# Performance work log

Hardware: AMD Instinct MI355X
Metric: run time of the kernel (lower is better)

The kernel has to match this reference:

```python
"""Hybrid streaming-encoder trunk: DEPTH layers, each with parallel head groups (Hymba style).

Every layer computes
  h = h + RMSNorm_post(W_o [DiffAttn | GLA | MultiPool](RMSNorm_pre(h) W_in))
  h = h + RMSNorm_post(W_down( GeGLU( causal_dwconv3( RMSNorm_pre(h) W_up ))))
All token mixers are chunk-causal with CHUNK = 64 frames.

Inputs:  x (BATCH, SEQ, D_MODEL) float32 plus per-layer stacked parameters.
Output:  (BATCH, SEQ, D_MODEL).
"""
import math
import jax, jax.numpy as jnp
from jax import lax
import numpy as np

D_MODEL = 4096
BATCH = 2
SEQ = 4096
DEPTH = 2

CHUNK = 64
Q_BLOCK = 128
EPS = 1e-6
A_HEADS = 8
A_DH = 128
A_WIDTH = A_HEADS * 2 * A_DH
B_HEADS = 4
B_DK = 128
B_DV = 256
B_WIDTH = B_HEADS * B_DV
GATE_RANK = 16
GATE_TAU = 16.0
POOL_WINDOWS = (2, 4, 8, 16)
N_POOL = len(POOL_WINDOWS)
POOL_CH = 256
C_WIDTH = N_POOL * POOL_CH
MIX_WIDTH = A_WIDTH + B_WIDTH + C_WIDTH
IN_SIZES = (A_WIDTH, A_WIDTH, A_WIDTH,
            B_HEADS * B_DK, B_HEADS * B_DK,
            B_WIDTH, B_WIDTH,
            GATE_RANK,
            C_WIDTH)
IN_COLS = int(sum(IN_SIZES))
IN_SPLITS = [int(s) for s in np.cumsum(IN_SIZES)[:-1]]
D_FF = 11008
CONV_K = 3


def rmsnorm(x, g):
    xf = x.astype(jnp.float32)
    y = xf * lax.rsqrt(jnp.mean(xf * xf, axis=-1, keepdims=True) + EPS)
    return (y * g.astype(jnp.float32)).astype(x.dtype)


def alibi_slopes(n_heads):
    return 2.0 ** (-8.0 * jnp.arange(1, n_heads + 1, dtype=jnp.float32) / n_heads)


def diff_attention(q, k, v, lam):
    """q, k: (B,S,H,2,DH); v: (B,S,H,2*DH); lam scalar. Block-causal chunk mask + ALiBi."""
    B, S, H = q.shape[0], q.shape[1], q.shape[2]
    E = v.shape[-1]
    scale = 1.0 / math.sqrt(A_DH)
    slopes = alibi_slopes(H)
    kpos = jnp.arange(S)
    kchunk = kpos // CHUNK
    k1, k2 = k[..., 0, :], k[..., 1, :]

    def block(i):
        start = i * Q_BLOCK
        qb = lax.dynamic_slice_in_dim(q, start, Q_BLOCK, axis=1)
        qpos = start + jnp.arange(Q_BLOCK)
        allowed = kchunk[None, :] <= (qpos // CHUNK)[:, None]
        dist = jnp.abs(qpos[:, None] - kpos[None, :]).astype(jnp.float32)
        bias = jnp.where(allowed[None], -slopes[:, None, None] * dist[None], -jnp.inf)

        def probs(qh, kh):
            s = jnp.einsum('bqhd,bkhd->bhqk', qh, kh).astype(jnp.float32) * scale + bias
            return jax.nn.softmax(s, axis=-1)

        attn = probs(qb[..., 0, :], k1) - lam * probs(qb[..., 1, :], k2)
        return jnp.einsum('bhqk,bkhe->bqhe', attn.astype(v.dtype), v)

    out = lax.map(block, jnp.arange(S // Q_BLOCK))
    return out.transpose(1, 0, 2, 3, 4).reshape(B, S, H, E)


def gla(q, k, v, log_a):
    """Chunked gated linear attention. q,k,log_a: (B,S,H,DK); v: (B,S,H,DV). Causal per frame."""
    dtype = v.dtype
    B, S, H, DK = q.shape
    DV = v.shape[-1]
    nc = S // CHUNK

    def to_chunks(t):
        return t.astype(jnp.float32).reshape(B, nc, CHUNK, H, t.shape[-1]).transpose(1, 0, 3, 2, 4)

    causal = jnp.tril(jnp.ones((CHUNK, CHUNK), dtype=bool))

    def step(state, inp):
        qc, kc, vc, gc = inp
        b = jnp.cumsum(gc, axis=2)
        diff = b[:, :, :, None, :] - b[:, :, None, :, :]
        decay = jnp.exp(jnp.where(causal[None, None, :, :, None], diff, -jnp.inf))
        a = jnp.einsum('bhtd,bhsd,bhtsd->bhts', qc, kc, decay)
        o = jnp.einsum('bhts,bhse->bhte', a, vc) + jnp.einsum('bhtd,bhde->bhte', qc * jnp.exp(b), state)
        b_last = b[:, :, -1:, :]
        new_state = jnp.exp(b_last[:, :, 0, :])[..., None] * state + \
            jnp.einsum('bhsd,bhse->bhde', kc * jnp.exp(b_last - b), vc)
        return new_state, o

    init = jnp.zeros((B, H, DK, DV), jnp.float32)
    _, o = lax.scan(step, init, (to_chunks(q), to_chunks(k), to_chunks(v), to_chunks(log_a)))
    return o.transpose(1, 0, 3, 2, 4).reshape(B, S, H, DV).astype(dtype)


def pool_mixer(u, w_pool, scale):
    """u (B,S,C_WIDTH): per group trailing mean over window w minus the token, group linear, channel scale."""
    B, S, _ = u.shape
    uf = u.astype(jnp.float32).reshape(B, S, N_POOL, POOL_CH)
    cs = jnp.concatenate([jnp.zeros((B, 1, N_POOL, POOL_CH), jnp.float32),
                          jnp.cumsum(uf, axis=1)], axis=1)
    hi = jnp.arange(1, S + 1)
    outs = []
    for g, w in enumerate(POOL_WINDOWS):
        lo = jnp.maximum(hi - w, 0)
        cnt = (hi - lo).astype(jnp.float32)
        win_sum = cs[:, 1:, g, :] - jnp.take(cs[:, :, g, :], lo, axis=1)
        outs.append(win_sum / cnt[None, :, None] - uf[:, :, g, :])
    d = jnp.stack(outs, axis=2).astype(u.dtype)
    y = jnp.einsum('bsgc,gcd->bsgd', d, w_pool).reshape(B, S, C_WIDTH)
    return y * scale


def causal_dwconv(z, w, b):
    """z (B,S,C), w (CONV_K,C), b (C): left-padded depthwise conv over positions."""
    S = z.shape[1]
    zp = jnp.pad(z, ((0, 0), (CONV_K - 1, 0), (0, 0)))
    y = b
    for t in range(CONV_K):
        y = y + zp[:, t:t + S] * w[t]
    return y


def setup_inputs(seed: int = 0) -> dict:
    key = jax.random.key(seed)
    ks = jax.random.split(key, 24)
    f32 = jnp.float32
    nrm = lambda k, shape, s: jax.random.normal(k, shape, f32) * s
    gain = lambda k, shape: 1.0 + 0.02 * jax.random.normal(k, shape, f32)
    L = DEPTH
    return {
        "x": nrm(ks[0], (BATCH, SEQ, D_MODEL), 1.0),
        "w_in": nrm(ks[1], (L, D_MODEL, IN_COLS), D_MODEL ** -0.5),
        "w_gate_lr2": nrm(ks[2], (L, GATE_RANK, B_HEADS * B_DK), GATE_RANK ** -0.5),
        "b_gate": nrm(ks[3], (L, B_HEADS * B_DK), 0.1),
        "lam_q1": nrm(ks[4], (L, A_DH), 0.1),
        "lam_k1": nrm(ks[5], (L, A_DH), 0.1),
        "lam_q2": nrm(ks[6], (L, A_DH), 0.1),
        "lam_k2": nrm(ks[7], (L, A_DH), 0.1),
        "g_subln": gain(ks[8], (L, 2 * A_DH)),
        "g_gla": gain(ks[9], (L, B_WIDTH)),
        "w_pool": nrm(ks[10], (L, N_POOL, POOL_CH, POOL_CH), POOL_CH ** -0.5),
        "pool_scale": gain(ks[11], (L, C_WIDTH)),
        "w_o": nrm(ks[12], (L, MIX_WIDTH, D_MODEL), MIX_WIDTH ** -0.5),
        "w_up": nrm(ks[13], (L, D_MODEL, 2 * D_FF), D_MODEL ** -0.5),
        "w_conv": nrm(ks[14], (L, CONV_K, 2 * D_FF), CONV_K ** -0.5),
        "b_conv": nrm(ks[15], (L, 2 * D_FF), 0.01),
        "w_down": nrm(ks[16], (L, D_FF, D_MODEL), D_FF ** -0.5),
        "g_pre_mix": gain(ks[17], (L, D_MODEL)),
        "g_post_mix": gain(ks[18], (L, D_MODEL)),
        "g_pre_ffn": gain(ks[19], (L, D_MODEL)),
        "g_post_ffn": gain(ks[20], (L, D_MODEL)),
    }


def reference(x, w_in, w_gate_lr2, b_gate, lam_q1, lam_k1, lam_q2, lam_k2, g_subln, g_gla,
              w_pool, pool_scale, w_o, w_up, w_conv, b_conv, w_down,
              g_pre_mix, g_post_mix, g_pre_ffn, g_post_ffn):
    B, S, _ = x.shape
    h = x
    for l in range(DEPTH):
        hn = rmsnorm(h, g_pre_mix[l])
        u = hn @ w_in[l]
        qa, ka, va, qb, kb, vb, gb, zlr, uc = jnp.split(u, IN_SPLITS, axis=-1)

        lam_init = 0.8 - 0.6 * math.exp(-0.3 * l)
        lam = (jnp.exp(jnp.sum(lam_q1[l].astype(jnp.float32) * lam_k1[l].astype(jnp.float32)))
               - jnp.exp(jnp.sum(lam_q2[l].astype(jnp.float32) * lam_k2[l].astype(jnp.float32)))
               + lam_init)
        oa = diff_attention(qa.reshape(B, S, A_HEADS, 2, A_DH),
                            ka.reshape(B, S, A_HEADS, 2, A_DH),
                            va.reshape(B, S, A_HEADS, 2 * A_DH), lam)
        oa = (rmsnorm(oa, g_subln[l]) * (1.0 - lam_init)).reshape(B, S, A_WIDTH)

        log_a = jax.nn.log_sigmoid(
            (zlr @ w_gate_lr2[l] + b_gate[l]).astype(jnp.float32)) / GATE_TAU
        ob = gla(qb.reshape(B, S, B_HEADS, B_DK) * (B_DK ** -0.5),
                 kb.reshape(B, S, B_HEADS, B_DK),
                 vb.reshape(B, S, B_HEADS, B_DV),
                 log_a.reshape(B, S, B_HEADS, B_DK))
        ob = rmsnorm(ob, g_gla[l].reshape(B_HEADS, B_DV)).reshape(B, S, B_WIDTH) * jax.nn.silu(gb)

        oc = pool_mixer(uc, w_pool[l], pool_scale[l])

        mix = jnp.concatenate([oa, ob, oc], axis=-1) @ w_o[l]
        h = h + rmsnorm(mix, g_post_mix[l])

        hn = rmsnorm(h, g_pre_ffn[l])
        z = causal_dwconv(hn @ w_up[l], w_conv[l], b_conv[l])
        gate, val = jnp.split(z, 2, axis=-1)
        f = (jax.nn.gelu(gate, approximate=True) * val) @ w_down[l]
        h = h + rmsnorm(f, g_post_ffn[l])
    return h
```

## Files before the change

### kernel.hip

```cpp
#ifndef MK_ONE_LAUNCH
#define MK_ONE_LAUNCH 1
#endif
#ifndef MK_DOUBLE_PHASE
#define MK_DOUBLE_PHASE (-1)
#endif
#include <hip/hip_runtime.h>
#include <stdint.h>
#include <stdio.h>

typedef unsigned short bf16_t;
typedef short bf16x8 __attribute__((ext_vector_type(8)));
typedef float f32x4 __attribute__((ext_vector_type(4)));
typedef float f32x16 __attribute__((ext_vector_type(16)));

constexpr int D = 4096, SEQ = 4096, M = 8192, DEPTH = 2;
constexpr int NIN = 10256, DFF = 11008, NUP = 22016;
constexpr int UNW = 7168, UTW = 3072;
constexpr float EPS = 1e-6f;
constexpr int UN_QA = 0, UN_KA = 2048, UN_QB = 4096, UN_KB = 4608, UN_GB = 5120, UN_UC = 6144;
constexpr int SRC_QA = 0, SRC_KA = 2048, SRC_VA = 4096, SRC_QB = 6144, SRC_KB = 6656, SRC_VB = 7168, SRC_GB = 8192, SRC_ZLR = 9216, SRC_UC = 9232;

constexpr size_t MiB = 1u << 20;
constexpr size_t WS_CTL = 0;
constexpr size_t WS_W0 = 1 * MiB;
constexpr size_t OFF_WN = 0, OFF_WT = 56 * MiB, OFF_WO = 80 * MiB, OFF_WUP = 112 * MiB, OFF_WDN = 284 * MiB, OFF_WP = 370 * MiB, W_LAYER = 371 * MiB;
constexpr size_t WS_HN = WS_W0 + 2 * W_LAYER;
constexpr size_t WS_UN = WS_HN + 64 * MiB;
constexpr size_t WS_UT = WS_UN + 112 * MiB;
constexpr size_t WS_ZLR = WS_UT + 48 * MiB;
constexpr size_t WS_MIX = WS_ZLR + 1 * MiB;
constexpr size_t WS_Y = WS_MIX + 64 * MiB;
constexpr size_t WS_Z = WS_Y + 128 * MiB;
constexpr size_t WS_F = WS_Z + 344 * MiB;
constexpr size_t WS_DP = WS_F + 172 * MiB;
constexpr size_t WS_END = WS_DP + 16 * MiB;

__device__ __forceinline__ bf16_t f2bf(float f) { unsigned u = __float_as_uint(f); u += 0x7fffu + ((u >> 16) & 1u); return (bf16_t)(u >> 16); }
__device__ __forceinline__ float bf2f(bf16_t b) { return __uint_as_float(((unsigned)b) << 16); }
__device__ __forceinline__ float wave_sum(float v) {
#pragma unroll
    for (int o = 1; o < 64; o <<= 1) v += __shfl_xor(v, o);
    return v;
}
__device__ __forceinline__ float wave_max(float v) {
#pragma unroll
    for (int o = 1; o < 64; o <<= 1) v = fmaxf(v, __shfl_xor(v, o));
    return v;
}

__global__ void k_cvt_t(const float* __restrict__ W, int ldw, int c0, bf16_t* __restrict__ Wt, int K, int r0) {
    __shared__ float t[64][65];
    const int nb = blockIdx.x, kb = blockIdx.y, tx = threadIdx.x & 63, ty = threadIdx.x >> 6;
    for (int i = ty; i < 64; i += 4) t[i][tx] = W[(size_t)(kb * 64 + i) * ldw + c0 + nb * 64 + tx];
    __syncthreads();
    for (int i = ty; i < 64; i += 4) Wt[(size_t)(r0 + nb * 64 + i) * K + kb * 64 + tx] = f2bf(t[tx][i]);
}

template <int OUTF32>
__global__ __launch_bounds__(256) void k_gemm(const bf16_t* __restrict__ A, int lda, const bf16_t* __restrict__ Bt, int ldb, void* C, int ldc, int K, const float* cscale) {
    const int wid = threadIdx.x >> 6, lane = threadIdx.x & 63, r = lane & 31, h = lane >> 5;
    const int m0 = blockIdx.y * 128 + (wid >> 1) * 64, n0 = blockIdx.x * 128 + (wid & 1) * 64;
    f32x16 acc[2][2];
#pragma unroll
    for (int i = 0; i < 2; ++i)
#pragma unroll
        for (int j = 0; j < 2; ++j)
#pragma unroll
            for (int e = 0; e < 16; ++e) acc[i][j][e] = 0.f;
    const bf16_t* a0 = A + (size_t)(m0 + r) * lda + 8 * h;
    const bf16_t* a1 = a0 + (size_t)32 * lda;
    const bf16_t* b0 = Bt + (size_t)(n0 + r) * ldb + 8 * h;
    const bf16_t* b1 = b0 + (size_t)32 * ldb;
    for (int k = 0; k < K; k += 16) {
        const bf16x8 fa0 = *(const bf16x8*)(a0 + k), fa1 = *(const bf16x8*)(a1 + k), fb0 = *(const bf16x8*)(b0 + k), fb1 = *(const bf16x8*)(b1 + k);
        acc[0][0] = __builtin_amdgcn_mfma_f32_32x32x16_bf16(fa0, fb0, acc[0][0], 0, 0, 0);
        acc[0][1] = __builtin_amdgcn_mfma_f32_32x32x16_bf16(fa0, fb1, acc[0][1], 0, 0, 0);
        acc[1][0] = __builtin_amdgcn_mfma_f32_32x32x16_bf16(fa1, fb0, acc[1][0], 0, 0, 0);
        acc[1][1] = __builtin_amdgcn_mfma_f32_32x32x16_bf16(fa1, fb1, acc[1][1], 0, 0, 0);
    }
#pragma unroll
    for (int i = 0; i < 2; ++i)
#pragma unroll
        for (int j = 0; j < 2; ++j)
#pragma unroll
            for (int e = 0; e < 16; ++e) {
                const int row = m0 + 32 * i + (e & 3) + 8 * (e >> 2) + 4 * h, col = n0 + 32 * j + r;
                float v = acc[i][j][e];
                if (OUTF32) ((float*)C)[(size_t)row * ldc + col] = v;
                else { if (cscale) v *= cscale[col]; ((bf16_t*)C)[(size_t)row * ldc + col] = f2bf(v); }
            }
}

__global__ __launch_bounds__(256) void k_norm(const float* X, float* H, const float* Y, const float* gpost, const float* gnext, bf16_t* HN) {
    const int row = blockIdx.x * 4 + (threadIdx.x >> 6), lane = threadIdx.x & 63;
    f32x4 hv[16];
    const f32x4* src = (const f32x4*)((X ? X : H) + (size_t)row * D) + lane;
#pragma unroll
    for (int j = 0; j < 16; ++j) hv[j] = src[64 * j];
    if (Y) {
        const f32x4* yp = (const f32x4*)(Y + (size_t)row * D) + lane;
        f32x4 yv[16]; float s = 0.f;
#pragma unroll
        for (int j = 0; j < 16; ++j) { yv[j] = yp[64 * j]; s += yv[j].x * yv[j].x + yv[j].y * yv[j].y + yv[j].z * yv[j].z + yv[j].w * yv[j].w; }
        const float rs = rsqrtf(wave_sum(s) * (1.f / D) + EPS);
#pragma unroll
        for (int j = 0; j < 16; ++j) { const f32x4 g = ((const f32x4*)gpost)[lane + 64 * j]; hv[j] += yv[j] * rs * g; }
    }
    if (X || Y) {
        f32x4* hp = (f32x4*)(H + (size_t)row * D) + lane;
#pragma unroll
        for (int j = 0; j < 16; ++j) hp[64 * j] = hv[j];
    }
    if (gnext) {
        float s = 0.f;
#pragma unroll
        for (int j = 0; j < 16; ++j) s += hv[j].x * hv[j].x + hv[j].y * hv[j].y + hv[j].z * hv[j].z + hv[j].w * hv[j].w;
        const float rs = rsqrtf(wave_sum(s) * (1.f / D) + EPS);
        uint2* op = (uint2*)(HN + (size_t)row * D) + lane;
#pragma unroll
        for (int j = 0; j < 16; ++j) { const f32x4 g = ((const f32x4*)gnext)[lane + 64 * j]; const f32x4 v = hv[j] * rs * g;
            uint2 o; o.x = (unsigned)f2bf(v.x) | ((unsigned)f2bf(v.y) << 16); o.y = (unsigned)f2bf(v.z) | ((unsigned)f2bf(v.w) << 16); op[64 * j] = o; }
    }
}

__global__ __launch_bounds__(256) void k_zlr(const bf16_t* HN, const float* w_in, float* ZLR) {
    const int row = blockIdx.x * 4 + (threadIdx.x >> 6), lane = threadIdx.x & 63;
    float acc[16];
#pragma unroll
    for (int j = 0; j < 16; ++j) acc[j] = 0.f;
    for (int k = lane; k < D; k += 64) {
        const float a = bf2f(HN[(size_t)row * D + k]);
        const f32x4* w = (const f32x4*)(w_in + (size_t)k * NIN + SRC_ZLR);
#pragma unroll
        for (int q = 0; q < 4; ++q) { const f32x4 wv = w[q]; acc[4 * q] += a * wv.x; acc[4 * q + 1] += a * wv.y; acc[4 * q + 2] += a * wv.z; acc[4 * q + 3] += a * wv.w; }
    }
#pragma unroll
    for (int j = 0; j < 16; ++j) acc[j] = wave_sum(acc[j]);
    if (lane == 0) {
#pragma unroll
        for (int j = 0; j < 16; ++j) ZLR[(size_t)row * 16 + j] = acc[j];
    }
}

__device__ __forceinline__ float lam_of(const float* q1, const float* k1, const float* q2, const float* k2, int lane, float lam_init) {
    float s1 = q1[lane] * k1[lane] + q1[lane + 64] * k1[lane + 64], s2 = q2[lane] * k2[lane] + q2[lane + 64] * k2[lane + 64];
    s1 = wave_sum(s1); s2 = wave_sum(s2);
    return expf(s1) - expf(s2) + lam_init;
}

__global__ __launch_bounds__(64) void k_attn_naive(const bf16_t* UN, const bf16_t* UT, bf16_t* MIX, const float* lq1, const float* lk1, const float* lq2, const float* lk2, const float* gsub, float lam_init) {
    __shared__ float sc[2][SEQ];
    __shared__ float qv[2][128];
    const int lane = threadIdx.x, q = blockIdx.x % SEQ, h = (blockIdx.x / SEQ) % 8, b = blockIdx.x / (SEQ * 8);
    const float lam = lam_of(lq1, lk1, lq2, lk2, lane, lam_init);
    const size_t tok = (size_t)b * SEQ + q;
    for (int i = lane; i < 256; i += 64) qv[i >> 7][i & 127] = bf2f(UN[tok * UNW + UN_QA + h * 256 + i]);
    __syncthreads();
    const int nk = (q / 64 + 1) * 64;
    const float slope = exp2f(-(float)(h + 1)), scale = 0.08838834764831845f;
    float mx[2] = {-INFINITY, -INFINITY};
    for (int j = lane; j < nk; j += 64) {
        const bf16_t* kp = UN + ((size_t)b * SEQ + j) * UNW + UN_KA + h * 256;
#pragma unroll
        for (int mp = 0; mp < 2; ++mp) {
            float d = 0.f;
            for (int c = 0; c < 128; c += 8) { const bf16x8 kv = *(const bf16x8*)(kp + mp * 128 + c);
#pragma unroll
                for (int e = 0; e < 8; ++e) d += qv[mp][c + e] * bf2f((bf16_t)kv[e]); }
            const float s = d * scale - slope * fabsf((float)(q - j));
            sc[mp][j] = s; mx[mp] = fmaxf(mx[mp], s);
        }
    }
    float l[2] = {0.f, 0.f};
#pragma unroll
    for (int mp = 0; mp < 2; ++mp) { mx[mp] = wave_max(mx[mp]); }
    for (int j = lane; j < nk; j += 64) {
#pragma unroll
        for (int mp = 0; mp < 2; ++mp) { const float p = expf(sc[mp][j] - mx[mp]); sc[mp][j] = p; l[mp] += p; }
    }
#pragma unroll
    for (int mp = 0; mp < 2; ++mp) l[mp] = wave_sum(l[mp]);
    const float i1 = 1.f / l[0], i2 = lam / l[1];
    for (int j = lane; j < nk; j += 64) sc[0][j] = sc[0][j] * i1 - sc[1][j] * i2;
    __syncthreads();
    float o[4] = {0.f, 0.f, 0.f, 0.f};
    for (int j = 0; j < nk; j += 8) {
#pragma unroll
        for (int i = 0; i < 4; ++i) {
            const bf16x8 vv = *(const bf16x8*)(UT + (size_t)(h * 256 + lane * 4 + i) * M + (size_t)b * SEQ + j);
#pragma unroll
            for (int e = 0; e < 8; ++e) o[i] += sc[0][j + e] * bf2f((bf16_t)vv[e]);
        }
    }
    float ss = o[0] * o[0] + o[1] * o[1] + o[2] * o[2] + o[3] * o[3];
    const float rs = rsqrtf(wave_sum(ss) * (1.f / 256.f) + EPS) * (1.f - lam_init);
#pragma unroll
    for (int i = 0; i < 4; ++i) MIX[tok * D + h * 256 + lane * 4 + i] = f2bf(o[i] * rs * gsub[lane * 4 + i]);
}

__global__ __launch_bounds__(256) void k_gla_naive(const bf16_t* UN, const bf16_t* UT, const float* ZLR, const float* w2, const float* bg, const float* ggla, bf16_t* MIX) {
    __shared__ float sa[128], sk[128], sq[128], red[4];
    const int e = threadIdx.x, h = blockIdx.x & 3, b = blockIdx.x >> 2;
    float S[128];
#pragma unroll
    for (int d = 0; d < 128; ++d) S[d] = 0.f;
    for (int t = 0; t < SEQ; ++t) {
        const size_t tok = (size_t)b * SEQ + t;
        if (e < 128) {
            float x = bg[h * 128 + e];
#pragma unroll
            for (int r = 0; r < 16; ++r) x += ZLR[tok * 16 + r] * w2[r * 512 + h * 128 + e];
            const float ls = fminf(x, 0.f) - log1pf(expf(-fabsf(x)));
            sa[e] = expf(ls * (1.f / 16.f));
            sk[e] = bf2f(UN[tok * UNW + UN_KB + h * 128 + e]);
            sq[e] = bf2f(UN[tok * UNW + UN_QB + h * 128 + e]) * 0.08838834764831845f;
        }
        __syncthreads();
        const float v = bf2f(UT[(size_t)(2048 + h * 256 + e) * M + tok]);
        float o = 0.f;
#pragma unroll
        for (int d = 0; d < 128; ++d) { S[d] = sa[d] * S[d] + sk[d] * v; o += sq[d] * S[d]; }
        const float ws = wave_sum(o * o);
        if ((e & 63) == 0) red[e >> 6] = ws;
        __syncthreads();
        const float ms = (red[0] + red[1] + red[2] + red[3]) * (1.f / 256.f);
        const float g = bf2f(UN[tok * UNW + UN_GB + h * 256 + e]);
        const float out = o * rsqrtf(ms + EPS) * ggla[h * 256 + e] * (g / (1.f + expf(-g)));
        MIX[tok * D + 2048 + h * 256 + e] = f2bf(out);
    }
}

__global__ void k_pool_d(const bf16_t* UN, bf16_t* DP) {
    const int idx = blockIdx.x * 256 + threadIdx.x, c = idx & 1023, tok = idx >> 10, t = tok & (SEQ - 1), g = c >> 8, w = 2 << g;
    const int lo = (t + 1 - w) > 0 ? (t + 1 - w) : 0;
    float s = 0.f;
    for (int j = lo; j <= t; ++j) s += bf2f(UN[(size_t)(tok - t + j) * UNW + UN_UC + c]);
    DP[(size_t)tok * 1024 + c] = f2bf(s / (float)(t + 1 - lo) - bf2f(UN[(size_t)tok * UNW + UN_UC + c]));
}

__device__ __forceinline__ float gelu_tanh(float x) { const float u = 0.7978845608028654f * (x + 0.044715f * x * x * x); return 0.5f * x * (1.f + tanhf(u)); }
__global__ void k_convglu(const bf16_t* Z, const float* wc, const float* bc, bf16_t* F) {
    const size_t idx = (size_t)blockIdx.x * 256 + threadIdx.x; const int c = (int)(idx % DFF); const size_t tok = idx / DFF; const int t = (int)(tok & (SEQ - 1));
    float gte = bc[c], val = bc[c + DFF];
#pragma unroll
    for (int j = 0; j < 3; ++j) { const int tt = t - 2 + j; if (tt >= 0) { const size_t r = (tok - 2 + j) * (size_t)NUP;
        gte += wc[j * NUP + c] * bf2f(Z[r + c]); val += wc[j * NUP + c + DFF] * bf2f(Z[r + c + DFF]); } }
    F[tok * DFF + c] = f2bf(gelu_tanh(gte) * val);
}


#define LAS __attribute__((address_space(3)))
#define GAS __attribute__((address_space(1)))
typedef unsigned u32x4 __attribute__((ext_vector_type(4)));
typedef unsigned u32x2 __attribute__((ext_vector_type(2)));
typedef float f32x2 __attribute__((ext_vector_type(2)));
typedef GAS unsigned gu32;
#define RLX_AGENT __ATOMIC_RELAXED, __HIP_MEMORY_SCOPE_AGENT
constexpr size_t WS_ZB = WS_DP;
constexpr size_t OFF_WZ = 370 * MiB + 512 * 1024;
constexpr int RING_BYTES = 141312, LDSCTL_OFF = RING_BYTES, MISC_OFF = LDSCTL_OFF + 320, LDS_BYTES = 147456;
constexpr int CW_BAR = 4096, CW_KMAX = 8192, CW_QUEUE = 12288;
constexpr size_t CTL_ZERO_BYTES = 64 * 1024;

__device__ __forceinline__ unsigned cvt_pk_bf16(float lo, float hi) { unsigned r; asm volatile("v_cvt_pk_bf16_f32 %0, %1, %2" : "=v"(r) : "v"(lo), "v"(hi)); return r; }

#define XB_TMO      128
#define XB_XCNT(j)  (256  + 64 * (j))
#define XB_XSUB(j)  (1280 + 64 * (j))
#define XB_XGEN(j)  (2304 + 64 * (j))
#define XB_TOP      3328
#define XB_TOPGEN   3392
#define XCD_BAR_WORDS 3456
#define XB_SPIN_CAP (1u << 18)
__device__ __forceinline__ unsigned xb_ld(unsigned* p)              { return __hip_atomic_load(p, __ATOMIC_RELAXED, __HIP_MEMORY_SCOPE_AGENT); }
__device__ __forceinline__ unsigned xb_add(unsigned* p, unsigned v) { return __hip_atomic_fetch_add(p, v, __ATOMIC_RELAXED, __HIP_MEMORY_SCOPE_AGENT); }
__device__ __forceinline__ unsigned xb_xcc_id() { return (unsigned)__builtin_amdgcn_s_getreg((3 << 11) | 20) & 0xFu; }
#define XB_SPIN(cond, bar) do { unsigned _sp = 0; while (cond) { __builtin_amdgcn_s_sleep(1); \
    if ((++_sp & 255u) == 0u) { if (xb_ld(&(bar)[XB_TMO])) break; if (_sp > XB_SPIN_CAP) { atomicAdd(&(bar)[XB_TMO], 1u); break; } } } } while (0)
struct XcdBarrier { unsigned* bar; unsigned x; volatile LAS unsigned* st; };
__device__ __forceinline__ XcdBarrier xcd_barrier_post(unsigned* bar, volatile LAS unsigned* st) {
    XcdBarrier b; b.bar = bar; b.x = xb_xcc_id(); b.st = st;
    if (threadIdx.x == 0) (void)xb_add(&bar[XB_XCNT(b.x)], 1u);
    return b;
}
__device__ __forceinline__ void xcd_barrier_complete(unsigned* bar, unsigned x, unsigned& nloc, unsigned& nx) {
    const unsigned G = gridDim.x * gridDim.y * gridDim.z;
    unsigned sum, cnt, mine, sp = 0u;
    for (;;) {
        sum = 0u; cnt = 0u; mine = 0u;
#pragma unroll
        for (unsigned j = 0; j < 16; ++j) { const unsigned c = xb_ld(&bar[XB_XCNT(j)]); sum += c; cnt += (c > 0u) ? 1u : 0u; mine = (j == x) ? c : mine; }
        if (sum == G) break;
        __builtin_amdgcn_s_sleep(1);
        if ((++sp & 255u) == 0u) { if (xb_ld(&bar[XB_TMO])) break; if (sp > XB_SPIN_CAP) { atomicAdd(&bar[XB_TMO], 1u); break; } }
    }
    nloc = mine > 0u ? mine : 1u; nx = cnt > 0u ? cnt : 1u;
}
__device__ __forceinline__ void xcd_barrier(const XcdBarrier& b) {
    asm volatile("s_waitcnt vmcnt(0)" ::: "memory");
    __syncthreads();
    if (threadIdx.x == 0) {
        unsigned* bar = b.bar;
        __builtin_amdgcn_s_waitcnt(0);
        unsigned nloc = b.st[0], nx = b.st[1];
        if (nloc == 0u) { xcd_barrier_complete(bar, b.x, nloc, nx); b.st[0] = nloc; b.st[1] = nx; }
        const unsigned old = xb_add(&bar[XB_XSUB(b.x)], 1u);
        const unsigned gen = old / nloc;
        if (old + 1u == (gen + 1u) * nloc) {
            __builtin_amdgcn_fence(__ATOMIC_RELEASE, "agent");
            asm volatile("s_waitcnt vmcnt(0)" ::: "memory");
            const unsigned og = xb_add(&bar[XB_TOP], 1u);
            const unsigned tg = og / nx;
            if (og + 1u == (tg + 1u) * nx) xb_add(&bar[XB_TOPGEN], 1u);
            else XB_SPIN(xb_ld(&bar[XB_TOPGEN]) == tg, bar);
            __builtin_amdgcn_fence(__ATOMIC_ACQUIRE, "agent");
            xb_add(&bar[XB_XGEN(b.x)], 1u);
            asm volatile("s_waitcnt vmcnt(0)" ::: "memory");
        } else {
            XB_SPIN(xb_ld(&bar[XB_XGEN(b.x)]) == gen, bar);
            __builtin_amdgcn_fence(__ATOMIC_ACQUIRE, "agent");
            asm volatile("s_waitcnt vmcnt(0)" ::: "memory");
        }
    }
    __syncthreads();
}

namespace pg8 {
constexpr int BM = 256, BK = 64, HALF = 128, HTB = HALF * BK * 2, STAGE_BYTES = 8 * HTB, NXCD = 8, WGM = 8;
__host__ __device__ __forceinline__ int lds_byte(int r, int c) { const int st = (r >> 4) * 2 + (c >> 5), rr = r & 15, cc = c & 31, ob = rr * 64 + cc * 2; return st * 1024 + (ob ^ (((ob >> 9) & 1) << 5)); }
__host__ __device__ __forceinline__ void stage_rc(int b, int& R, int& C) { const int st = b / 1024, sb = b % 1024, swz = sb ^ (((sb >> 9) & 1) << 5); R = (st >> 1) * 16 + swz / 64; C = (st & 1) * 32 + (swz % 64) / 2; }
__host__ __device__ __forceinline__ int perm32(int rho) { const int n = rho >> 4, i = rho & 15; return 8 * (i >> 2) + 4 * n + (i & 3); }

struct Unit { int pm, pn, kind; };
struct Gemm { const bf16_t* A[2]; const bf16_t* Bt[2]; int lda, ldb, K; };

__device__ __forceinline__ void tile_of(int wgid, int nM, int nN, int& pm, int& pn) {
    const int nwg = nM * nN; { const int q = nwg / NXCD, r = nwg % NXCD, xcd = wgid % NXCD, off = wgid / NXCD; wgid = (xcd < r ? xcd * (q + 1) : r * (q + 1) + (xcd - r) * q) + off; }
    const int nig = WGM * nN, gid = wgid / nig, fm = gid * WGM, gsz = (nM - fm) < WGM ? (nM - fm) : WGM;
    pm = fm + ((wgid % nig) % gsz); pn = (wgid % nig) / gsz;
}
struct Order2 {
    int nM0, nN0, nM1, nN1, G, c;
    __device__ __forceinline__ bool next(int i, Unit& u) const {
        const int L = i * G + c, n0 = nM0 * nN0;
        if (L < n0) { u.kind = 0; tile_of(L, nM0, nN0, u.pm, u.pn); return true; }
        if (L < n0 + nM1 * nN1) { u.kind = 1; tile_of(L - n0, nM1, nN1, u.pm, u.pn); return true; }
        return false;
    }
    __device__ __forceinline__ void a_ready(const Unit&) const {}
    __device__ __forceinline__ void done(const Unit&) const {}
};

struct EpiBf16 {
    static constexpr bool PERM = true;
    bf16_t* O[2]; int ldc[2];
    __device__ __forceinline__ void operator()(const f32x4 (&acc)[2][2][4][2], const Unit& u, int wr, int wc, int fr, int fq) const {
        const int row0 = u.pm * BM + wr * 64 + fr, col0 = u.pn * BM + wc * 32 + 8 * fq;
        bf16_t* base = u.kind ? O[1] : O[0]; const int ld = u.kind ? ldc[1] : ldc[0];
#pragma unroll
        for (int ai = 0; ai < 2; ++ai)
#pragma unroll
            for (int m = 0; m < 4; ++m) { bf16_t* rowp = base + (size_t)(row0 + ai * HALF + m * 16) * ld + col0;
#pragma unroll
                for (int bj = 0; bj < 2; ++bj) { const f32x4 v0 = acc[ai][bj][m][0], v1 = acc[ai][bj][m][1];
                    u32x4 w; w.x = cvt_pk_bf16(v0[0], v0[1]); w.y = cvt_pk_bf16(v0[2], v0[3]); w.z = cvt_pk_bf16(v1[0], v1[1]); w.w = cvt_pk_bf16(v1[2], v1[3]);
                    *(u32x4*)(rowp + bj * HALF) = w; } }
    }
};
struct EpiF32 {
    static constexpr bool PERM = false;
    float* C; int ldc;
    __device__ __forceinline__ void operator()(const f32x4 (&acc)[2][2][4][2], const Unit& u, int wr, int wc, int fr, int fq) const {
        const int row0 = u.pm * BM + wr * 64 + fr, col0 = u.pn * BM + wc * 32 + 4 * fq;
#pragma unroll
        for (int ai = 0; ai < 2; ++ai)
#pragma unroll
            for (int m = 0; m < 4; ++m) { float* rowp = C + (size_t)(row0 + ai * HALF + m * 16) * ldc + col0;
#pragma unroll
                for (int bj = 0; bj < 2; ++bj)
#pragma unroll
                    for (int n = 0; n < 2; ++n) *(f32x4*)(rowp + bj * HALF + n * 16) = acc[ai][bj][m][n]; }
    }
};


__device__ __forceinline__ float dpp_ror1(float x) { return __int_as_float(__builtin_amdgcn_update_dpp(0, __float_as_int(x), 0x121, 0xf, 0xf, false)); }
__device__ __forceinline__ float dpp_ror2(float x) { return __int_as_float(__builtin_amdgcn_update_dpp(0, __float_as_int(x), 0x122, 0xf, 0xf, false)); }
__device__ __forceinline__ float gelu_tanh_e(float x) { const float u = 1.5957691216057308f * (x + 0.044715f * x * x * x); return x * __builtin_amdgcn_rcpf(1.f + __expf(-u)); }
struct EpiConvGlu {
    static constexpr bool PERM = true;
    bf16_t* F; float* ZB; const float* wcv; const float* bcv; LAS unsigned char* halo;
    __device__ __forceinline__ void operator()(const f32x4 (&acc)[2][2][4][2], const Unit& u, int wr, int wc, int fr, int fq) const {
        const int colt = wc * 32 + 8 * fq, ch = u.pn * 128 + colt;
        LAS float* HL = (LAS float*)halo;
        if (fr >= 14) {
#pragma unroll
            for (int ai = 0; ai < 2; ++ai) { const int blk = 2 * ai + wr;
#pragma unroll
                for (int bj = 0; bj < 2; ++bj)
#pragma unroll
                    for (int n = 0; n < 2; ++n) { const f32x4 v = acc[ai][bj][3][n];
                        if (blk < 3) *(LAS f32x4*)(HL + ((blk + 1) * 2 + (fr - 14)) * 256 + bj * 128 + colt + 4 * n) = v;
                        else *(f32x4*)(ZB + ((size_t)u.pm * 4 + 2 + (fr - 14)) * NUP + bj * DFF + ch + 4 * n) = v; } }
        }
        if (wr == 0 && fr < 2) {
#pragma unroll
            for (int bj = 0; bj < 2; ++bj)
#pragma unroll
                for (int n = 0; n < 2; ++n) *(f32x4*)(ZB + ((size_t)u.pm * 4 + fr) * NUP + bj * DFF + ch + 4 * n) = acc[0][bj][0][n];
        }
        asm volatile("s_waitcnt lgkmcnt(0)" ::: "memory"); __builtin_amdgcn_s_barrier(); asm volatile("" ::: "memory");
#pragma unroll
        for (int n = 0; n < 2; ++n) {
            float wg[3][4], wv[3][4], bg[4], bv[4];
#pragma unroll
            for (int j = 0; j < 3; ++j) { const f32x4 a = *(const f32x4*)(wcv + (size_t)j * NUP + ch + 4 * n), b = *(const f32x4*)(wcv + (size_t)j * NUP + DFF + ch + 4 * n);
#pragma unroll
                for (int e = 0; e < 4; ++e) { wg[j][e] = a[e]; wv[j][e] = b[e]; } }
            { const f32x4 a = *(const f32x4*)(bcv + ch + 4 * n), b = *(const f32x4*)(bcv + DFF + ch + 4 * n);
#pragma unroll
              for (int e = 0; e < 4; ++e) { bg[e] = a[e]; bv[e] = b[e]; } }
#pragma unroll
            for (int ai = 0; ai < 2; ++ai) { const int blk = 2 * ai + wr;
                f32x4 pg = (f32x4){0.f, 0.f, 0.f, 0.f}, pv = (f32x4){0.f, 0.f, 0.f, 0.f};
                if (blk > 0 && fr >= 14) { pg = *(const LAS f32x4*)(HL + (blk * 2 + (fr - 14)) * 256 + colt + 4 * n); pv = *(const LAS f32x4*)(HL + (blk * 2 + (fr - 14)) * 256 + 128 + colt + 4 * n); }
#pragma unroll
                for (int m = 0; m < 4; ++m) { float o[4];
#pragma unroll
                    for (int j = 0; j < 4; ++j) {
                        const float g0 = acc[ai][0][m][n][j], v0 = acc[ai][1][m][n][j];
                        const float g1 = dpp_ror1(fr == 15 ? pg[j] : g0), g2 = dpp_ror2(fr >= 14 ? pg[j] : g0);
                        const float v1 = dpp_ror1(fr == 15 ? pv[j] : v0), v2 = dpp_ror2(fr >= 14 ? pv[j] : v0);
                        const float gt = bg[j] + wg[0][j] * g2 + wg[1][j] * g1 + wg[2][j] * g0, vl = bv[j] + wv[0][j] * v2 + wv[1][j] * v1 + wv[2][j] * v0;
                        o[j] = gelu_tanh_e(gt) * vl; }
                    u32x2 w; w.x = cvt_pk_bf16(o[0], o[1]); w.y = cvt_pk_bf16(o[2], o[3]);
                    *(u32x2*)(F + (size_t)(u.pm * BM + ai * HALF + wr * 64 + m * 16 + fr) * DFF + ch + 4 * n) = w;
                    pg = acc[ai][0][m][n]; pv = acc[ai][1][m][n]; }
            }
        }
    }
};

template <class Epi, class Sched, bool ALIGN_EPI, bool SP2>
__device__ __forceinline__ void gemm_phase(LAS unsigned char* lds, const Gemm g, const Sched& S, const Epi& E) {
    int tid = threadIdx.x; asm volatile("" : "+v"(tid));
    const int wid = __builtin_amdgcn_readfirstlane(tid >> 6), lane = tid & 63, wr = wid >> 2, wc = wid & 3, fr = lane & 15, fq = lane >> 4;
    const int K = g.K, nt = K / BK;
    unsigned voffA[2], voffB[2];
#pragma unroll
    for (int i = 0; i < 2; ++i) { int R, C; stage_rc(tid * 16 + i * 8192, R, C); const int Rb = Epi::PERM ? ((R & ~31) + perm32(R & 31)) : R;
        voffA[i] = (unsigned)(R * g.lda + C) * 2u; voffB[i] = (unsigned)(Rb * g.ldb + C) * 2u; }
    const size_t kstep = (size_t)(BK * 2);
    const size_t hstepA = (size_t)HALF * g.lda * 2, hstepB = (size_t)HALF * g.ldb * 2;
    const size_t tstepA = 2 * hstepA, tstepB = 2 * hstepB;
    const unsigned ldsw = (unsigned)wid * 1024u;
    const int aoff = lds_byte(wr * 64 + fr, fq * 8), boff = lds_byte(wc * 32 + fr, fq * 8);
#define PG8_SA(b, h) (((b) * 2 + (h)) * HTB)
#define PG8_SB(b, h) ((4 + (b) * 2 + (h)) * HTB)
#define PG8_STAGE(bufoff, gbase, voff) do { _Pragma("unroll") for (int _i = 0; _i < 2; ++_i) \
        __builtin_amdgcn_global_load_lds((const unsigned*)((const char*)(gbase) + (voff)[_i]), (LAS unsigned*)(lds + (bufoff) + ldsw + _i * 8192), 16, 0, 0); } while (0)
#define PG8_LDA(dst, b, h) do { _Pragma("unroll") for (int m = 0; m < 4; ++m) _Pragma("unroll") for (int k = 0; k < 2; ++k) dst[m][k] = *(const LAS bf16x8*)(lds + PG8_SA(b, h) + aoff + m * 2048 + k * 1024); } while (0)
#define PG8_LDB(dst, b, h) do { _Pragma("unroll") for (int n = 0; n < 2; ++n) _Pragma("unroll") for (int k = 0; k < 2; ++k) dst[n][k] = *(const LAS bf16x8*)(lds + PG8_SB(b, h) + boff + n * 2048 + k * 1024); } while (0)
#define PG8_MMA(ai, bj, At, Bt) do { __builtin_amdgcn_s_setprio(1); _Pragma("unroll") for (int m = 0; m < 4; ++m) _Pragma("unroll") for (int n = 0; n < 2; ++n) _Pragma("unroll") for (int k = 0; k < 2; ++k) \
        acc[ai][bj][m][n] = __builtin_amdgcn_mfma_f32_16x16x32_bf16(Bt[n][k], At[m][k], acc[ai][bj][m][n], 0, 0, 0); __builtin_amdgcn_s_setprio(0); } while (0)
#define PG8_WAIT_V(n) asm volatile("s_waitcnt vmcnt(" #n ")" ::: "memory")
#define PG8_WAIT_L(n) asm volatile("s_waitcnt lgkmcnt(" #n ")" ::: "memory")
#define PG8_BAR __builtin_amdgcn_s_barrier()
#define PG8_SCHED __builtin_amdgcn_sched_barrier(0)
    Unit cur, nxt; int ui = 0;
    if (!S.next(0, cur)) return;
    f32x4 acc[2][2][4][2];
#pragma unroll
    for (int a = 0; a < 2; ++a)
#pragma unroll
        for (int b = 0; b < 2; ++b)
#pragma unroll
            for (int m = 0; m < 4; ++m)
#pragma unroll
                for (int n = 0; n < 2; ++n) acc[a][b][m][n] = (f32x4){0.f, 0.f, 0.f, 0.f};
    bf16x8 At[4][2], B0[2][2], B1[2][2];
    const char* cA = (const char*)(cur.kind ? g.A[1] : g.A[0]) + (size_t)cur.pm * tstepA; const char* cB = (const char*)(cur.kind ? g.Bt[1] : g.Bt[0]) + (size_t)cur.pn * tstepB;
    S.a_ready(cur);
    if constexpr (SP2) {
        PG8_STAGE(PG8_SB(0, 0), cB, voffB); PG8_STAGE(PG8_SB(0, 1), cB + hstepB, voffB); PG8_STAGE(PG8_SA(0, 0), cA, voffA); PG8_STAGE(PG8_SA(0, 1), cA + hstepA, voffA);
        if (wr == 1) PG8_BAR;
        PG8_WAIT_V(2); PG8_BAR;
        PG8_STAGE(PG8_SB(1, 0), cB + kstep, voffB); PG8_STAGE(PG8_SA(1, 0), cA + kstep, voffA); PG8_STAGE(PG8_SB(1, 1), cB + hstepB + kstep, voffB);
        PG8_WAIT_V(6); PG8_BAR;
    } else {
        PG8_STAGE(PG8_SB(0, 0), cB, voffB); PG8_STAGE(PG8_SA(0, 0), cA, voffA); PG8_STAGE(PG8_SB(0, 1), cB + hstepB, voffB); PG8_STAGE(PG8_SA(0, 1), cA + hstepA, voffA);
        if (wr == 1) PG8_BAR;
        PG8_WAIT_V(4); PG8_BAR;
        PG8_STAGE(PG8_SB(1, 0), cB + kstep, voffB); PG8_STAGE(PG8_SA(1, 0), cA + kstep, voffA); PG8_STAGE(PG8_SB(1, 1), cB + hstepB + kstep, voffB);
        PG8_WAIT_V(6); PG8_BAR;
    }
    for (;;) {
        const bool has_next = S.next(ui + 1, nxt);
        const char* nA = has_next ? (const char*)(nxt.kind ? g.A[1] : g.A[0]) + (size_t)nxt.pm * tstepA : cA; const char* nB = has_next ? (const char*)(nxt.kind ? g.Bt[1] : g.Bt[0]) + (size_t)nxt.pn * tstepB : cB;
        for (int t = 0; t < nt; t += 2) {
            const bool last = (t == nt - 2);
            const char* a1 = cA + (size_t)(t + 1) * kstep;
            const char* a2 = last ? nA : cA + (size_t)(t + 2) * kstep; const char* b2 = last ? nB : cB + (size_t)(t + 2) * kstep;
            const char* a3 = a2 + kstep; const char* b3 = b2 + kstep;
            if (last && has_next) S.a_ready(nxt);
            if constexpr (SP2) {
            PG8_LDB(B0, 0, 0); PG8_LDB(B1, 0, 1); PG8_SCHED; PG8_LDA(At, 0, 0); PG8_STAGE(PG8_SA(1, 1), a1 + hstepA, voffA);
            PG8_WAIT_V(8); PG8_WAIT_L(0); PG8_BAR; PG8_MMA(0, 0, At, B0); PG8_MMA(0, 1, At, B1); PG8_BAR; PG8_SCHED;
            PG8_LDA(At, 0, 1); PG8_STAGE(PG8_SB(0, 0), b2, voffB); PG8_STAGE(PG8_SB(0, 1), b2 + hstepB, voffB); PG8_STAGE(PG8_SA(0, 0), a2, voffA);
            PG8_WAIT_V(8); PG8_WAIT_L(0); PG8_BAR; PG8_MMA(1, 0, At, B0); PG8_MMA(1, 1, At, B1); PG8_BAR; PG8_SCHED;
            PG8_LDB(B0, 1, 0); PG8_LDB(B1, 1, 1); PG8_SCHED; PG8_LDA(At, 1, 0); PG8_STAGE(PG8_SA(0, 1), a2 + hstepA, voffA);
            PG8_WAIT_V(8); PG8_WAIT_L(0); PG8_BAR; PG8_MMA(0, 0, At, B0); PG8_MMA(0, 1, At, B1); PG8_BAR; PG8_SCHED;
            PG8_LDA(At, 1, 1); PG8_STAGE(PG8_SB(1, 0), b3, voffB); PG8_STAGE(PG8_SB(1, 1), b3 + hstepB, voffB); PG8_STAGE(PG8_SA(1, 0), a3, voffA);
            PG8_WAIT_V(8); PG8_WAIT_L(0); PG8_BAR; PG8_MMA(1, 0, At, B0); PG8_MMA(1, 1, At, B1); PG8_BAR; PG8_SCHED;
            } else {
            PG8_LDB(B0, 0, 0); PG8_SCHED; PG8_LDA(At, 0, 0); PG8_STAGE(PG8_SA(1, 1), a1 + hstepA, voffA);
            PG8_WAIT_L(8); PG8_BAR; PG8_WAIT_L(0); PG8_MMA(0, 0, At, B0); PG8_BAR; PG8_SCHED;
            PG8_LDB(B1, 0, 1); PG8_STAGE(PG8_SB(0, 0), b2, voffB);
            PG8_BAR; PG8_WAIT_L(0); PG8_MMA(0, 1, At, B1); PG8_BAR;
            PG8_LDA(At, 0, 1); PG8_STAGE(PG8_SA(0, 0), a2, voffA);
            PG8_BAR; PG8_WAIT_L(0); PG8_MMA(1, 0, At, B0); PG8_BAR; PG8_SCHED;
            PG8_STAGE(PG8_SB(0, 1), b2 + hstepB, voffB);
            PG8_WAIT_V(6); PG8_BAR; PG8_MMA(1, 1, At, B1); PG8_BAR;
            PG8_LDB(B0, 1, 0); PG8_SCHED; PG8_LDA(At, 1, 0); PG8_STAGE(PG8_SA(0, 1), a2 + hstepA, voffA);
            PG8_WAIT_L(8); PG8_BAR; PG8_WAIT_L(0); PG8_MMA(0, 0, At, B0); PG8_BAR; PG8_SCHED;
            PG8_LDB(B1, 1, 1); PG8_STAGE(PG8_SB(1, 0), b3, voffB);
            PG8_BAR; PG8_WAIT_L(0); PG8_MMA(0, 1, At, B1); PG8_BAR;
            PG8_LDA(At, 1, 1); PG8_STAGE(PG8_SA(1, 0), a3, voffA);
            PG8_BAR; PG8_WAIT_L(0); PG8_MMA(1, 0, At, B0); PG8_BAR; PG8_SCHED;
            PG8_STAGE(PG8_SB(1, 1), b3 + hstepB, voffB);
            PG8_WAIT_V(6); PG8_BAR; PG8_MMA(1, 1, At, B1); PG8_BAR;
            }
        }
        if constexpr (ALIGN_EPI) { if (wr == 0) PG8_BAR; }
        E(acc, cur, wr, wc, fr, fq); S.done(cur);
        if (!has_next) break;
#pragma unroll
        for (int a = 0; a < 2; ++a)
#pragma unroll
            for (int b = 0; b < 2; ++b)
#pragma unroll
                for (int m = 0; m < 4; ++m)
#pragma unroll
                    for (int n = 0; n < 2; ++n) acc[a][b][m][n] = (f32x4){0.f, 0.f, 0.f, 0.f};
        cur = nxt; cA = nA; cB = nB; ++ui;
        if constexpr (ALIGN_EPI) { if (wr == 1) PG8_BAR; }
    }
    PG8_WAIT_V(0);
    if constexpr (!ALIGN_EPI) { if (wr == 0) PG8_BAR; }
    PG8_BAR;
#undef PG8_SA
#undef PG8_SB
#undef PG8_STAGE
#undef PG8_LDA
#undef PG8_LDB
#undef PG8_MMA
#undef PG8_WAIT_V
#undef PG8_WAIT_L
#undef PG8_BAR
#undef PG8_SCHED
}
}
#ifndef PG8_SP2
#define PG8_SP2 true
#endif
#ifndef PG8_ALIGN
#define PG8_ALIGN true
#endif

constexpr size_t WS_GLA = WS_Z;
constexpr size_t GLA_LT = 0, GLA_OI = 64 * MiB, GLA_ST = 96 * MiB, GLA_QT = 128 * MiB, GLA_DEC = 136 * MiB;
__device__ __forceinline__ int crow(int i, int hh) { return (i & 3) + 8 * (i >> 2) + 4 * hh; }
#define MFMA32(a, b, c) __builtin_amdgcn_mfma_f32_32x32x16_bf16((a), (b), (c), 0, 0, 0)
#define WG_BAR() do { asm volatile("s_waitcnt vmcnt(0) lgkmcnt(0)" ::: "memory"); __builtin_amdgcn_s_barrier(); asm volatile("" ::: "memory"); } while (0)

__device__ __forceinline__ f32x16 mma_lds(const LAS bf16_t* A, int pa, const LAS bf16_t* B, int pb, int K, f32x16 acc, int r, int hh) {
    const LAS bf16_t* ap = A + r * pa + 8 * hh; const LAS bf16_t* bp = B + r * pb + 8 * hh;
    for (int k = 0; k < K; k += 16) acc = MFMA32(*(const LAS bf16x8*)(ap + k), *(const LAS bf16x8*)(bp + k), acc);
    return acc;
}

namespace att {
constexpr float LOG2E = 1.4426950408889634f, C1 = 0.08838834764831845f * LOG2E, THRL = 8.f;
constexpr int KP = 528, VP = 144, VBYTES = 256 * VP, KBYTES = 64 * KP, ABUF = VBYTES + KBYTES, XP = 1040;
__device__ __forceinline__ void stage_tile(LAS unsigned char* buf, const char* kt, const char* vt, int wave, int lane) {
    asm volatile("" : "+v"(lane));
#pragma unroll
    for (int i = 0; i < 5; ++i) { const int iv = wave + 8 * i; if (iv < 36) { const unsigned q = iv * 64 + lane, row = q / 9u, cp = q - 9u * row, cc = cp < 8u ? cp : 7u;
        __builtin_amdgcn_global_load_lds((const GAS unsigned*)(vt + (row * (unsigned)(M * 2) + cc * 16u)), (LAS unsigned*)(buf + iv * 1024), 16, 0, 0); } }
#pragma unroll
    for (int i = 0; i < 5; ++i) { const int ik = wave + 8 * i; if (ik < 33) { const unsigned q = ik * 64 + lane, row = q / 33u, cp = q - 33u * row, cc = cp < 32u ? cp : 31u;
        __builtin_amdgcn_global_load_lds((const GAS unsigned*)(kt + (row * (unsigned)(UNW * 2) + cc * 16u)), (LAS unsigned*)(buf + VBYTES + ik * 1024), 16, 0, 0); } }
}
constexpr float TSKIP = 64.f;
__device__ __forceinline__ void unit(LAS unsigned char* lds, const bf16_t* UN, const bf16_t* UT, bf16_t* MIX, const unsigned* KMAX, int b, int h, int qb, float lam, const float* gsub, float post_scale, int wave, int lane) {
    const int mp = wave >> 2, wq = wave & 3, r = lane & 31, hh = lane >> 5;
    const int q0 = qb * 128 + wq * 32, qpos = q0 + r, cw = q0 >> 6;
    const float C2 = __uint_as_float((unsigned)(127 - (h + 1)) << 23) * LOG2E;
    const char* kt = (const char*)(UN + (size_t)(b * SEQ) * UNW + UN_KA + h * 256);
    const char* vt = (const char*)(UT + (size_t)(h * 256) * M + (size_t)b * SEQ);
    bf16x8 qf[8];
    { const bf16_t* qp = UN + (size_t)(b * SEQ + qpos) * UNW + UN_QA + h * 256 + mp * 128 + 8 * hh;
#pragma unroll
      for (int kk = 0; kk < 8; ++kk) qf[kk] = *(const bf16x8*)(qp + 16 * kk); }
    unsigned long long mask;
    { float qs = 0.f;
#pragma unroll
      for (int kk = 0; kk < 8; ++kk)
#pragma unroll
          for (int e = 0; e < 8; ++e) { const float x = bf2f((bf16_t)qf[kk][e]); qs += x * x; }
      { auto rr = __builtin_amdgcn_permlane32_swap(__float_as_uint(qs), __float_as_uint(qs), false, false); qs = __uint_as_float(rr[0]) + __uint_as_float(rr[1]); }
#pragma unroll
      for (int o = 1; o < 32; o <<= 1) qs = fmaxf(qs, __shfl_xor(qs, o));
      const float qn = sqrtf(qs) * 1.001f;
      const float km = __uint_as_float(__hip_atomic_load(KMAX + ((b * 8 + h) * 2 + mp) * 64 + lane, __ATOMIC_RELAXED, __HIP_MEMORY_SCOPE_AGENT)) * 1.001f;
      const float kcw = __uint_as_float(__builtin_amdgcn_readlane(__float_as_uint(km), cw));
      const int md = q0 - (64 * lane + 63);
      const bool need = (lane <= cw) && (C1 * qn * (km + kcw) - C2 * (float)(md > 0 ? md : 0) >= -TSKIP);
      mask = __ballot(need); }
    volatile LAS unsigned long long* masks = (volatile LAS unsigned long long*)(lds + LDSCTL_OFF + 512);
    if (lane == 0) masks[wave] = mask;
    f32x16 O[8];
#pragma unroll
    for (int eb = 0; eb < 8; ++eb)
#pragma unroll
        for (int i = 0; i < 16; ++i) O[eb][i] = 0.f;
    float m_ref = -INFINITY, l_acc = 0.f;
    WG_BAR();
    unsigned long long rem = 0ull;
#pragma unroll
    for (int w = 0; w < 8; ++w) { const unsigned long long mw = masks[w]; rem |= ((unsigned long long)__builtin_amdgcn_readfirstlane((unsigned)(mw >> 32)) << 32) | (unsigned long long)__builtin_amdgcn_readfirstlane((unsigned)mw); }
    int j = __builtin_ctzll(rem); rem &= rem - 1ull;
    stage_tile(lds, kt + (size_t)j * 64 * UNW * 2, vt + (size_t)j * 128, wave, lane);
    const int kbase = VBYTES + r * KP + mp * 256 + hh * 16, vbase = r * VP + hh * 16;
    for (int it = 0;; ++it) {
        WG_BAR();
        LAS unsigned char* buf = lds + (it & 1) * ABUF;
        const int jn = rem ? __builtin_ctzll(rem) : -1;
        if (jn >= 0) { rem &= rem - 1ull; stage_tile(lds + ((it + 1) & 1) * ABUF, kt + (size_t)jn * 64 * UNW * 2, vt + (size_t)jn * 128, wave, lane); }
        if ((mask >> j) & 1ull) {
            const LAS unsigned char* kp = buf + kbase; const LAS unsigned char* vp = buf + vbase;
#pragma unroll
            for (int hf = 0; hf < 2; ++hf) {
                f32x16 p0;
#pragma unroll
                for (int i = 0; i < 16; ++i) p0[i] = 0.f;
#pragma unroll
                for (int kk = 0; kk < 8; ++kk) p0 = MFMA32(*(const LAS bf16x8*)(kp + hf * 32 * KP + kk * 32), qf[kk], p0);
                const float base0 = (float)(qpos - 64 * j - 32 * hf - 4 * hh);
                float pmax = -INFINITY;
#pragma unroll
                for (int i = 0; i < 16; ++i) { const float off = (float)((i & 3) + 8 * (i >> 2));
                    p0[i] = fmaf(p0[i], C1, -C2 * fabsf(base0 - off)); pmax = fmaxf(pmax, p0[i]); }
                { auto rr = __builtin_amdgcn_permlane32_swap(__float_as_uint(pmax), __float_as_uint(pmax), false, false); pmax = fmaxf(__uint_as_float(rr[0]), __uint_as_float(rr[1])); }
                if (!__all(pmax - m_ref <= THRL)) {
                    const float mn = fmaxf(m_ref, pmax), alpha = __builtin_amdgcn_exp2f(m_ref - mn); m_ref = mn; l_acc *= alpha;
#pragma unroll
                    for (int eb = 0; eb < 8; ++eb)
#pragma unroll
                        for (int i = 0; i < 16; ++i) O[eb][i] *= alpha;
                }
                float ps = 0.f;
#pragma unroll
                for (int i = 0; i < 16; ++i) { p0[i] = __builtin_amdgcn_exp2f(p0[i] - m_ref); ps += p0[i]; }
                l_acc += ps;
                bf16x8 pf[2];
#define PK4(P, BASE, OUT) do { const unsigned a0 = cvt_pk_bf16(P[BASE + 0], P[BASE + 1]), a1 = cvt_pk_bf16(P[BASE + 2], P[BASE + 3]); \
    const unsigned b0 = cvt_pk_bf16(P[BASE + 4], P[BASE + 5]), b1 = cvt_pk_bf16(P[BASE + 6], P[BASE + 7]); \
    auto r0 = __builtin_amdgcn_permlane32_swap(a0, b0, false, false); auto r1 = __builtin_amdgcn_permlane32_swap(a1, b1, false, false); \
    u32x4 w = {r0[0], r1[0], r0[1], r1[1]}; OUT = *reinterpret_cast<bf16x8*>(&w); } while (0)
                PK4(p0, 0, pf[0]); PK4(p0, 8, pf[1]);
#undef PK4
#define LDV(EB, S2) (*(const LAS bf16x8*)(vp + (EB) * 32 * VP + (4 * hf + 2 * (S2)) * 16))
                { bf16x8 va[4] = {LDV(0, 0), LDV(0, 1), LDV(1, 0), LDV(1, 1)};
#pragma unroll
                  for (int eb = 0; eb < 8; eb += 2) { bf16x8 vn[4];
                      if (eb < 6) { vn[0] = LDV(eb + 2, 0); vn[1] = LDV(eb + 2, 1); vn[2] = LDV(eb + 3, 0); vn[3] = LDV(eb + 3, 1); }
                      O[eb] = MFMA32(va[0], pf[0], O[eb]); O[eb + 1] = MFMA32(va[2], pf[0], O[eb + 1]); O[eb] = MFMA32(va[1], pf[1], O[eb]); O[eb + 1] = MFMA32(va[3], pf[1], O[eb + 1]);
                      __builtin_amdgcn_sched_barrier(0);
                      if (eb < 6) { va[0] = vn[0]; va[1] = vn[1]; va[2] = vn[2]; va[3] = vn[3]; } } }
#undef LDV
            }
        }
        if (jn < 0) break;
        j = jn;
    }
    { auto rr = __builtin_amdgcn_permlane32_swap(__float_as_uint(l_acc), __float_as_uint(l_acc), false, false); l_acc = __uint_as_float(rr[0]) + __uint_as_float(rr[1]); }
    WG_BAR();
    LAS unsigned char* xp = lds + (wq * 32 + r) * XP + hh * 16;
    if (mp == 1) {
        const float inv = lam / l_acc;
#pragma unroll
        for (int eb = 0; eb < 8; ++eb)
#pragma unroll
            for (int g4 = 0; g4 < 4; ++g4) { const f32x4 v = {O[eb][4 * g4] * inv, O[eb][4 * g4 + 1] * inv, O[eb][4 * g4 + 2] * inv, O[eb][4 * g4 + 3] * inv};
                *(LAS f32x4*)(xp + (8 * eb + 2 * g4) * 16) = v; }
    }
    WG_BAR();
    if (mp == 0) {
        const float inv = 1.f / l_acc; float ss = 0.f;
#pragma unroll
        for (int eb = 0; eb < 8; ++eb) {
#pragma unroll
            for (int g4 = 0; g4 < 4; ++g4) { const f32x4 x = *(const LAS f32x4*)(xp + (8 * eb + 2 * g4) * 16);
#pragma unroll
                for (int e = 0; e < 4; ++e) { const float v = O[eb][4 * g4 + e] * inv - x[e]; O[eb][4 * g4 + e] = v; ss += v * v; } }
            asm volatile("" ::: "memory"); }
        { auto rr = __builtin_amdgcn_permlane32_swap(__float_as_uint(ss), __float_as_uint(ss), false, false); ss = __uint_as_float(rr[0]) + __uint_as_float(rr[1]); }
        const float rs = rsqrtf(ss * (1.f / 256.f) + EPS) * post_scale;
        bf16_t* op = MIX + (size_t)(b * SEQ + qpos) * D + h * 256 + 4 * hh; const float* gp = gsub + 4 * hh;
#pragma unroll
        for (int eb = 0; eb < 8; ++eb) {
#pragma unroll
            for (int g4 = 0; g4 < 4; ++g4) { const int e0 = 32 * eb + 8 * g4; const f32x4 g = *(const f32x4*)(gp + e0);
                u32x2 w; w.x = cvt_pk_bf16(O[eb][4 * g4] * rs * g[0], O[eb][4 * g4 + 1] * rs * g[1]); w.y = cvt_pk_bf16(O[eb][4 * g4 + 2] * rs * g[2], O[eb][4 * g4 + 3] * rs * g[3]);
                *(u32x2*)(op + e0) = w; }
            asm volatile("" ::: "memory"); }
    }
    WG_BAR();
}
}

namespace gla {
constexpr int O_LA = 0, O_ZL = 32768, O_QT = 36864, O_KT = 54272, O_KHT = 71680, O_VT = 90112, O_AM = 0;
constexpr int PQ = 136, PS = 72;
__device__ __forceinline__ void g1_unit(LAS unsigned char* lds, const bf16_t* UN, const bf16_t* UT, const float* ZLR, const float* w2, const float* bgate, unsigned char* gs, int u, int tid, int wave, int lane) {
    const int c = u & 63, h = (u >> 6) & 3, b = u >> 8; const size_t tok0 = (size_t)b * SEQ + c * 64;
    LAS float* LA = (LAS float*)(lds + O_LA); LAS float* ZL = (LAS float*)(lds + O_ZL);
    LAS bf16_t* QT = (LAS bf16_t*)(lds + O_QT); LAS bf16_t* KT = (LAS bf16_t*)(lds + O_KT); LAS bf16_t* KHT = (LAS bf16_t*)(lds + O_KHT); LAS bf16_t* VT = (LAS bf16_t*)(lds + O_VT); LAS bf16_t* AM = (LAS bf16_t*)(lds + O_AM);
    if (tid < 256) *(LAS f32x4*)(ZL + tid * 4) = *(const f32x4*)(ZLR + tok0 * 16 + tid * 4);
#pragma unroll
    for (int i = 0; i < 4; ++i) { const int id = tid + 512 * i, row = id >> 3, ch = id & 7;
        *(LAS u32x4*)(VT + row * PS + ch * 8) = *(const u32x4*)(UT + (size_t)(2048 + h * 256 + row) * M + tok0 + ch * 8); }
    WG_BAR();
    const int d = tid & 127, qd = tid >> 7;
    float bt[16];
    { float w[16];
#pragma unroll
      for (int rr = 0; rr < 16; ++rr) w[rr] = w2[rr * 512 + h * 128 + d];
      const float bias = bgate[h * 128 + d]; float run = 0.f;
#pragma unroll
      for (int i = 0; i < 16; ++i) { const int t = qd * 16 + i; float x = bias;
#pragma unroll
          for (int rr = 0; rr < 16; ++rr) x += ZL[t * 16 + rr] * w[rr];
          const float ls = fminf(x, 0.f) - log1pf(__expf(-fabsf(x)));
          run += ls * (1.f / 16.f); bt[i] = run; }
      WG_BAR();
      ZL[qd * 128 + d] = run; }
    WG_BAR();
    float off = 0.f, btot = 0.f;
#pragma unroll
    for (int q = 0; q < 4; ++q) { const float p = ZL[q * 128 + d]; btot += p; if (q < qd) off += p; }
    bf16_t* QTg = (bf16_t*)(gs + GLA_QT) + (size_t)u * 64 * 128;
#pragma unroll
    for (int i = 0; i < 16; ++i) { const int t = qd * 16 + i; const float bb = bt[i] + off;
        const float qv = bf2f(UN[(tok0 + t) * UNW + UN_QB + h * 128 + d]) * 0.08838834764831845f, kv = bf2f(UN[(tok0 + t) * UNW + UN_KB + h * 128 + d]);
        const bf16_t qt = f2bf(qv * __expf(bb));
        QT[t * PQ + d] = qt; QTg[t * 128 + d] = qt; KT[t * PQ + d] = f2bf(kv * __expf(-bb)); KHT[d * PS + t] = f2bf(kv * __expf(btot - bb)); }
    if (qd == 0) ((float*)(gs + GLA_DEC))[(size_t)u * 128 + d] = __expf(btot);
    WG_BAR();
    const int r = lane & 31, hh = lane >> 5;
    f32x16 zero;
#pragma unroll
    for (int i = 0; i < 16; ++i) zero[i] = 0.f;
    if (wave < 4) {
        const int mi = wave >> 1, ni = wave & 1;
        const f32x16 a = mma_lds(QT + 32 * mi * PQ, PQ, KT + 32 * ni * PQ, PQ, 128, zero, r, hh);
#pragma unroll
        for (int i = 0; i < 16; ++i) { const int t = 32 * mi + crow(i, hh), s = 32 * ni + r; AM[t * PS + s] = f2bf(s <= t ? a[i] : 0.f); }
    }
    { float* LT = (float*)(gs + GLA_LT) + (size_t)u * 256 * 128;
#pragma unroll
      for (int db = 0; db < 4; ++db) { const f32x16 a = mma_lds(VT + 32 * wave * PS, PS, KHT + 32 * db * PS, PS, 64, zero, r, hh);
#pragma unroll
          for (int i = 0; i < 16; ++i) LT[(size_t)(32 * wave + crow(i, hh)) * 128 + 32 * db + r] = a[i]; } }
    WG_BAR();
    { float* OI = (float*)(gs + GLA_OI) + (size_t)u * 64 * 256;
#pragma unroll
      for (int tb = 0; tb < 2; ++tb) { const f32x16 a = mma_lds(AM + 32 * tb * PS, PS, VT + 32 * wave * PS, PS, 64, zero, r, hh);
#pragma unroll
          for (int i = 0; i < 16; ++i) OI[(size_t)(32 * tb + crow(i, hh)) * 256 + 32 * wave + r] = a[i]; } }
    WG_BAR();
}
__device__ __forceinline__ void g2_scan(unsigned char* gs, int p) {
    const int bh = p >> 14, rem = p & 16383, e = rem >> 6, d2 = (rem & 63) * 2;
    const float* LT = (const float*)(gs + GLA_LT); const float* DEC = (const float*)(gs + GLA_DEC); bf16_t* ST = (bf16_t*)(gs + GLA_ST);
    float s0 = 0.f, s1 = 0.f;
#pragma unroll 8
    for (int c = 0; c < 64; ++c) { const size_t u = (size_t)bh * 64 + c;
        *(unsigned*)(ST + (u * 256 + e) * 128 + d2) = cvt_pk_bf16(s0, s1);
        const f32x2 dc = *(const f32x2*)(DEC + u * 128 + d2), lv = *(const f32x2*)(LT + (u * 256 + e) * 128 + d2);
        s0 = dc.x * s0 + lv.x; s1 = dc.y * s1 + lv.y; }
}
__device__ __forceinline__ void g3_unit(LAS unsigned char* lds, const bf16_t* UN, unsigned char* gs, const float* ggla, bf16_t* MIX, int u, int tid, int wave, int lane) {
    const int c = u & 63, h = (u >> 6) & 3, b = u >> 8; const size_t tok0 = (size_t)b * SEQ + c * 64;
    LAS bf16_t* QT = (LAS bf16_t*)lds; LAS bf16_t* STs = (LAS bf16_t*)(lds + 17408); LAS float* OT = (LAS float*)lds;
    const bf16_t* QTg = (const bf16_t*)(gs + GLA_QT) + (size_t)u * 64 * 128; const bf16_t* ST = (const bf16_t*)(gs + GLA_ST) + (size_t)u * 256 * 128;
#pragma unroll
    for (int i = 0; i < 2; ++i) { const int id = tid + 512 * i, row = id >> 4, ch = id & 15; *(LAS u32x4*)(QT + row * PQ + ch * 8) = *(const u32x4*)(QTg + row * 128 + ch * 8); }
#pragma unroll
    for (int i = 0; i < 8; ++i) { const int id = tid + 512 * i, row = id >> 4, ch = id & 15; *(LAS u32x4*)(STs + row * PQ + ch * 8) = *(const u32x4*)(ST + row * 128 + ch * 8); }
    const int r = lane & 31, hh = lane >> 5;
    const float* OI = (const float*)(gs + GLA_OI) + (size_t)u * 64 * 256;
    f32x16 acc[2];
#pragma unroll
    for (int tb = 0; tb < 2; ++tb)
#pragma unroll
        for (int i = 0; i < 16; ++i) acc[tb][i] = OI[(size_t)(32 * tb + crow(i, hh)) * 256 + 32 * wave + r];
    WG_BAR();
#pragma unroll
    for (int tb = 0; tb < 2; ++tb) acc[tb] = mma_lds(QT + 32 * tb * PQ, PQ, STs + 32 * wave * PQ, PQ, 128, acc[tb], r, hh);
    WG_BAR();
#pragma unroll
    for (int tb = 0; tb < 2; ++tb)
#pragma unroll
        for (int i = 0; i < 16; ++i) OT[(32 * tb + crow(i, hh)) * 260 + 32 * wave + r] = acc[tb][i];
    WG_BAR();
    { const int t = tid >> 3, part = tid & 7; const LAS float* op = OT + t * 260 + part * 32; float v[32]; float ss = 0.f;
#pragma unroll
      for (int q = 0; q < 8; ++q) { const f32x4 x = *(const LAS f32x4*)(op + 4 * q); v[4 * q] = x[0]; v[4 * q + 1] = x[1]; v[4 * q + 2] = x[2]; v[4 * q + 3] = x[3]; ss += x[0] * x[0] + x[1] * x[1] + x[2] * x[2] + x[3] * x[3]; }
      ss += __shfl_xor(ss, 1); ss += __shfl_xor(ss, 2); ss += __shfl_xor(ss, 4);
      const float rs = rsqrtf(ss * (1.f / 256.f) + EPS);
      const bf16_t* gbp = UN + (tok0 + t) * UNW + UN_GB + h * 256 + part * 32; const float* gg = ggla + h * 256 + part * 32;
      bf16_t* mp = MIX + (tok0 + t) * D + 2048 + h * 256 + part * 32;
#pragma unroll
      for (int q = 0; q < 4; ++q) { const bf16x8 gv = *(const bf16x8*)(gbp + 8 * q); float o[8];
#pragma unroll
          for (int e = 0; e < 8; ++e) { const float g = bf2f((bf16_t)gv[e]); o[e] = v[8 * q + e] * rs * gg[8 * q + e] * (g / (1.f + __expf(-g))); }
          u32x4 w; w.x = cvt_pk_bf16(o[0], o[1]); w.y = cvt_pk_bf16(o[2], o[3]); w.z = cvt_pk_bf16(o[4], o[5]); w.w = cvt_pk_bf16(o[6], o[7]);
          *(u32x4*)(mp + 8 * q) = w; } }
    WG_BAR();
}
}

__device__ __forceinline__ void pool_unit(LAS unsigned char* lds, const bf16_t* UN, const bf16_t* WP, const float* pscale, bf16_t* MIX, int pu, int tid, int wave, int lane) {
    const int g = pu & 3, rb = pu >> 2, w = 2 << g; const size_t tok0 = (size_t)rb * 128;
    LAS bf16_t* DT = (LAS bf16_t*)lds; constexpr int PD = 264;
    { const int c = tid & 255, half = tid >> 8, tf = (int)(tok0 & (SEQ - 1)) + 64 * half;
      const bf16_t* up = UN + (tok0 + 64 * half) * UNW + UN_UC + g * 256 + c;
      float s = 0.f;
      for (int j = 1; j < w; ++j) if (tf - j >= 0) s += bf2f(up[-(ptrdiff_t)j * UNW]);
      for (int i = 0; i < 64; ++i) { const int t = tf + i; const float ut = bf2f(up[(size_t)i * UNW]);
          s += ut; const int cnt = (t + 1 < w) ? t + 1 : w;
          DT[(64 * half + i) * PD + c] = f2bf(s / (float)cnt - ut);
          if (t + 1 - w >= 0) s -= bf2f(up[(ptrdiff_t)(i + 1 - w) * UNW]); } }
    WG_BAR();
    const int r = lane & 31, hh = lane >> 5;
    f32x16 acc[4];
#pragma unroll
    for (int mb = 0; mb < 4; ++mb)
#pragma unroll
        for (int i = 0; i < 16; ++i) acc[mb][i] = 0.f;
    const bf16_t* bp = WP + (size_t)g * 65536 + (size_t)(32 * wave + r) * 256 + 8 * hh;
#pragma unroll 4
    for (int ks = 0; ks < 16; ++ks) { const bf16x8 bf = *(const bf16x8*)(bp + 16 * ks);
#pragma unroll
        for (int mb = 0; mb < 4; ++mb) acc[mb] = MFMA32(*(const LAS bf16x8*)(DT + (32 * mb + r) * PD + 16 * ks + 8 * hh), bf, acc[mb]); }
    const int n = 32 * wave + r; const float sc = pscale[g * 256 + n];
#pragma unroll
    for (int mb = 0; mb < 4; ++mb)
#pragma unroll
        for (int i = 0; i < 16; ++i) MIX[(tok0 + 32 * mb + crow(i, hh)) * D + 3072 + g * 256 + n] = f2bf(acc[mb][i] * sc);
    WG_BAR();
}

#define LDS_WAIT() asm volatile("s_waitcnt lgkmcnt(0)" ::: "memory")
#define VM_WAIT() asm volatile("s_waitcnt vmcnt(0)" ::: "memory")
__device__ __forceinline__ unsigned pk2(float lo, float hi) { return (unsigned)f2bf(lo) | ((unsigned)f2bf(hi) << 16); }

__device__ __forceinline__ void cvt_item(const float* __restrict__ W, int ldw, int srccol, int nvalid, bf16_t* __restrict__ Wt, int K, int dstrow, int k0, LAS float* scr, int lane) {
    const int c = lane & 31;
#pragma unroll 8
    for (int i = 0; i < 32; ++i) { const int kk = 2 * i + (lane >> 5); scr[kk * 33 + c] = (c < nvalid) ? W[(size_t)(k0 + kk) * ldw + srccol + c] : 0.f; }
    LDS_WAIT(); asm volatile("" ::: "memory");
    const int c8 = lane & 7;
#pragma unroll
    for (int j = 0; j < 4; ++j) { const int n = (lane >> 3) + 8 * j; const LAS float* s = scr + (8 * c8) * 33 + n;
        u32x4 o; o.x = pk2(s[0 * 33], s[1 * 33]); o.y = pk2(s[2 * 33], s[3 * 33]); o.z = pk2(s[4 * 33], s[5 * 33]); o.w = pk2(s[6 * 33], s[7 * 33]);
        *(u32x4*)(Wt + (size_t)(dstrow + n) * K + k0 + 8 * c8) = o; }
    LDS_WAIT(); asm volatile("" ::: "memory");
}
__device__ __forceinline__ int win_src_col(int d) {
    if (d < 2048) return d + (SRC_QA - 0);
    if (d < 4096) return d + (SRC_KA - 2048);
    if (d < 4608) return d + (SRC_QB - 4096);
    if (d < 5120) return d + (SRC_KB - 4608);
    if (d < 6144) return d + (SRC_GB - 5120);
    if (d < 7168) return d + (SRC_UC - 6144);
    if (d < 9216) return d + (SRC_VA - 7168);
    return d + (SRC_VB - 9216);
}
constexpr int I_IN = 64 * 320, I_Z = 64, I_O = 64 * 128, I_UP = 64 * 688, I_DN = 172 * 128, I_P = 128, I_LAYER = I_IN + I_Z + I_O + I_UP + I_DN + I_P;

__device__ __forceinline__ void norm_row(const float* X, float* H, const bf16_t* Y, const float* gpost, const float* gnext, bf16_t* HN, int row, int lane) {
    f32x4 hv[16];
    const f32x4* src = (const f32x4*)((X ? X : H) + (size_t)row * D) + lane;
#pragma unroll
    for (int j = 0; j < 16; ++j) hv[j] = src[64 * j];
    if (Y) {
        const u32x2* yp = (const u32x2*)(Y + (size_t)row * D) + lane;
        f32x4 yv[16]; float s = 0.f;
#pragma unroll
        for (int j = 0; j < 16; ++j) { const u32x2 w = yp[64 * j]; yv[j] = (f32x4){__uint_as_float(w.x << 16), __uint_as_float(w.x & 0xffff0000u), __uint_as_float(w.y << 16), __uint_as_float(w.y & 0xffff0000u)}; s += yv[j].x * yv[j].x + yv[j].y * yv[j].y + yv[j].z * yv[j].z + yv[j].w * yv[j].w; }
        const float rs = rsqrtf(wave_sum(s) * (1.f / D) + EPS);
#pragma unroll
        for (int j = 0; j < 16; ++j) { const f32x4 g = ((const f32x4*)gpost)[lane + 64 * j]; hv[j] += yv[j] * rs * g; }
    }
    if (X || Y) {
        f32x4* hp = (f32x4*)(H + (size_t)row * D) + lane;
#pragma unroll
        for (int j = 0; j < 16; ++j) hp[64 * j] = hv[j];
    }
    if (gnext) {
        float s = 0.f;
#pragma unroll
        for (int j = 0; j < 16; ++j) s += hv[j].x * hv[j].x + hv[j].y * hv[j].y + hv[j].z * hv[j].z + hv[j].w * hv[j].w;
        const float rs = rsqrtf(wave_sum(s) * (1.f / D) + EPS);
        u32x2* op = (u32x2*)(HN + (size_t)row * D) + lane;
#pragma unroll
        for (int j = 0; j < 16; ++j) { const f32x4 g = ((const f32x4*)gnext)[lane + 64 * j]; const f32x4 v = hv[j] * rs * g;
            u32x2 o; o.x = cvt_pk_bf16(v.x, v.y); o.y = cvt_pk_bf16(v.z, v.w); op[64 * j] = o; }
    }
}

__device__ __forceinline__ void zlr_rows(const bf16_t* HN, const bf16_t* WZ, float* ZLR, int rb, LAS unsigned char* lds, int tid, int wave, int lane) {
    const int r = lane & 31, h = lane >> 5;
    f32x16 acc;
#pragma unroll
    for (int e = 0; e < 16; ++e) acc[e] = 0.f;
    const bf16_t* ap = HN + (size_t)(rb * 32 + r) * D + wave * 512 + 8 * h;
    const bf16_t* bp = WZ + (size_t)r * D + wave * 512 + 8 * h;
#pragma unroll 8
    for (int k = 0; k < 512; k += 16) acc = __builtin_amdgcn_mfma_f32_32x32x16_bf16(*(const bf16x8*)(ap + k), *(const bf16x8*)(bp + k), acc, 0, 0, 0);
    LAS float* red = (LAS float*)lds;
    if (r < 16) {
#pragma unroll
        for (int e = 0; e < 16; ++e) red[(wave * 32 + (e & 3) + 8 * (e >> 2) + 4 * h) * 16 + r] = acc[e];
    }
    __syncthreads();
    { const int row = tid >> 4, n = tid & 15; float s = 0.f;
#pragma unroll
      for (int w = 0; w < 8; ++w) s += red[(w * 32 + row) * 16 + n];
      ZLR[(size_t)(rb * 32 + row) * 16 + n] = s; }
    __syncthreads();
}


__device__ __forceinline__ void fix_rows(const float* ZB, const float* wc, const float* bc, bf16_t* F, int it) {
    const int c4 = it % (DFF / 4), rest = it / (DFF / 4), rr = rest & 1, ti = rest >> 1, pm = ti + 1 + ti / 15, c0 = c4 * 4;
    const float* zb = ZB + (size_t)pm * 4 * NUP; const float* zp = zb - (size_t)4 * NUP;
    const float* r0 = zb + (size_t)rr * NUP; const float* r1 = rr ? zb : zp + (size_t)3 * NUP; const float* r2 = rr ? zp + (size_t)3 * NUP : zp + (size_t)2 * NUP;
    const f32x4 g0 = *(const f32x4*)(r0 + c0), g1 = *(const f32x4*)(r1 + c0), g2 = *(const f32x4*)(r2 + c0), v0 = *(const f32x4*)(r0 + DFF + c0), v1 = *(const f32x4*)(r1 + DFF + c0), v2 = *(const f32x4*)(r2 + DFF + c0);
    const f32x4 wg0 = *(const f32x4*)(wc + c0), wg1 = *(const f32x4*)(wc + NUP + c0), wg2 = *(const f32x4*)(wc + 2 * NUP + c0), wv0 = *(const f32x4*)(wc + DFF + c0), wv1 = *(const f32x4*)(wc + NUP + DFF + c0), wv2 = *(const f32x4*)(wc + 2 * NUP + DFF + c0);
    const f32x4 gt = *(const f32x4*)(bc + c0) + wg0 * g2 + wg1 * g1 + wg2 * g0, vl = *(const f32x4*)(bc + DFF + c0) + wv0 * v2 + wv1 * v1 + wv2 * v0;
    u32x2 w; w.x = cvt_pk_bf16(pg8::gelu_tanh_e(gt[0]) * vl[0], pg8::gelu_tanh_e(gt[1]) * vl[1]); w.y = cvt_pk_bf16(pg8::gelu_tanh_e(gt[2]) * vl[2], pg8::gelu_tanh_e(gt[3]) * vl[3]);
    *(u32x2*)(F + (size_t)(pm * 256 + rr) * DFF + c0) = w;
}
__device__ __forceinline__ void knorm_rows(const bf16_t* UN, unsigned* KMAX, int rb, LAS unsigned char* lds, int tid) {
    const int row = tid >> 4, hm = tid & 15; const size_t tok = (size_t)rb * 32 + row;
    const bf16_t* kp = UN + tok * UNW + UN_KA + hm * 128; float s = 0.f;
#pragma unroll
    for (int c = 0; c < 16; ++c) { const bf16x8 v = *(const bf16x8*)(kp + 8 * c);
#pragma unroll
        for (int e = 0; e < 8; ++e) { const float x = bf2f((bf16_t)v[e]); s += x * x; } }
    LAS float* red = (LAS float*)lds;
    red[hm * 33 + row] = sqrtf(s);
    __syncthreads();
    if (tid < 16) { float m = 0.f;
#pragma unroll
        for (int r2 = 0; r2 < 32; ++r2) m = fmaxf(m, red[tid * 33 + r2]);
        const int b = (int)(((size_t)rb * 32) >> 12), tile = (int)((((size_t)rb * 32) & (SEQ - 1)) >> 6);
        __hip_atomic_fetch_max(KMAX + (b * 16 + tid) * 64 + tile, __float_as_uint(m), __ATOMIC_RELAXED, __HIP_MEMORY_SCOPE_AGENT); }
    __syncthreads();
}
__device__ __forceinline__ float gelu_tanh_fast(float x) { const float u = 1.5957691216057308f * (x + 0.044715f * x * x * x); return x / (1.f + __expf(-u)); }
__device__ __forceinline__ void conv_run(const bf16_t* Z, const float* wc, const float* bc, bf16_t* F, int run, int tid) {
    const size_t t0 = (size_t)run * 32; const bool first = ((run * 32) & (SEQ - 1)) == 0;
    for (int oc = tid; oc < DFF / 8; oc += 512) {
        const int c0 = oc * 8;
        float wg[3][8], wv[3][8], bg[8], bv[8];
#pragma unroll
        for (int j = 0; j < 3; ++j)
#pragma unroll
            for (int q = 0; q < 2; ++q) { const f32x4 a = *(const f32x4*)(wc + (size_t)j * NUP + c0 + 4 * q), b = *(const f32x4*)(wc + (size_t)j * NUP + DFF + c0 + 4 * q);
#pragma unroll
                for (int e = 0; e < 4; ++e) { wg[j][4 * q + e] = a[e]; wv[j][4 * q + e] = b[e]; } }
#pragma unroll
        for (int q = 0; q < 2; ++q) { const f32x4 a = *(const f32x4*)(bc + c0 + 4 * q), b = *(const f32x4*)(bc + DFF + c0 + 4 * q);
#pragma unroll
            for (int e = 0; e < 4; ++e) { bg[4 * q + e] = a[e]; bv[4 * q + e] = b[e]; } }
        float g2[8], g1[8], v2[8], v1[8];
        if (first) {
#pragma unroll
            for (int e = 0; e < 8; ++e) { g2[e] = 0.f; g1[e] = 0.f; v2[e] = 0.f; v1[e] = 0.f; }
        } else {
            const bf16x8 a2 = *(const bf16x8*)(Z + (t0 - 2) * NUP + c0), a1 = *(const bf16x8*)(Z + (t0 - 1) * NUP + c0), b2 = *(const bf16x8*)(Z + (t0 - 2) * NUP + DFF + c0), b1 = *(const bf16x8*)(Z + (t0 - 1) * NUP + DFF + c0);
#pragma unroll
            for (int e = 0; e < 8; ++e) { g2[e] = bf2f((bf16_t)a2[e]); g1[e] = bf2f((bf16_t)a1[e]); v2[e] = bf2f((bf16_t)b2[e]); v1[e] = bf2f((bf16_t)b1[e]); }
        }
#pragma unroll 4
        for (int r = 0; r < 32; ++r) {
            const bf16x8 a0 = *(const bf16x8*)(Z + (t0 + r) * NUP + c0), b0 = *(const bf16x8*)(Z + (t0 + r) * NUP + DFF + c0);
            float o[8];
#pragma unroll
            for (int e = 0; e < 8; ++e) { const float g0 = bf2f((bf16_t)a0[e]), v0 = bf2f((bf16_t)b0[e]);
                const float gt = bg[e] + wg[0][e] * g2[e] + wg[1][e] * g1[e] + wg[2][e] * g0, vl = bv[e] + wv[0][e] * v2[e] + wv[1][e] * v1[e] + wv[2][e] * v0;
                o[e] = gelu_tanh_fast(gt) * vl; g2[e] = g1[e]; g1[e] = g0; v2[e] = v1[e]; v1[e] = v0; }
            u32x4 w; w.x = cvt_pk_bf16(o[0], o[1]); w.y = cvt_pk_bf16(o[2], o[3]); w.z = cvt_pk_bf16(o[4], o[5]); w.w = cvt_pk_bf16(o[6], o[7]);
            *(u32x4*)(F + (t0 + r) * DFF + c0) = w;
        }
    }
}

constexpr int NPH = 21;
struct Args { const float* in[21]; float* out; unsigned char* ws; int ph_lo, ph_hi; };

__device__ __forceinline__ const void* lds_ptr(volatile LAS unsigned* A, int i) {
    const unsigned lo = __builtin_amdgcn_readfirstlane(A[2 * i]), hi = __builtin_amdgcn_readfirstlane(A[2 * i + 1]);
    return (const void*)(const GAS void*)(((unsigned long long)hi << 32) | (unsigned long long)lo);
}
constexpr int ARGS_OFF = RING_BYTES + 1024;
template <int LO, int HI> __global__ void __launch_bounds__(512, 2) fwd(Args args) {
    extern __shared__ __attribute__((aligned(16))) unsigned char lds_raw[];
    LAS unsigned char* lds = (LAS unsigned char*)lds_raw;
    volatile LAS unsigned* MISC = (volatile LAS unsigned*)(lds + MISC_OFF);
    volatile LAS unsigned* AP = (volatile LAS unsigned*)(lds + ARGS_OFF);
    const int wave = __builtin_amdgcn_readfirstlane((int)threadIdx.x >> 6);
#define FRESH_TID() int tid = threadIdx.x; asm volatile("" : "+v"(tid)); const int lane = tid & 63
#define P(i) ((const float*)lds_ptr(AP, (i)))
#define WSP() ((unsigned char*)lds_ptr(AP, 22))
    const int G = gridDim.x; const int bx = blockIdx.x; const int vcu = (G % 8 == 0) ? (bx % 8) * (G / 8) + bx / 8 : bx;
    constexpr int lo = LO, hi = HI;
    for (int u = threadIdx.x; u < (LDS_BYTES - LDSCTL_OFF) / 4; u += 512) ((LAS unsigned*)(lds + LDSCTL_OFF))[u] = 0u;
    __syncthreads();
    if (threadIdx.x == 0) {
        volatile LAS unsigned long long* A8 = (volatile LAS unsigned long long*)(lds + ARGS_OFF);
#pragma unroll
        for (int i = 0; i < 21; ++i) A8[i] = (unsigned long long)args.in[i];
        A8[21] = (unsigned long long)args.out; A8[22] = (unsigned long long)args.ws;
    }
    __syncthreads();
    XcdBarrier bar; bar.bar = (unsigned*)(WSP() + WS_CTL) + CW_BAR; bar.x = 0; bar.st = nullptr;
    if (hi - lo > 1) bar = xcd_barrier_post((unsigned*)(WSP() + WS_CTL) + CW_BAR, MISC + 8);
#define IN(k) (lo <= (k) && (k) < hi)
#define BOTH(k) (IN(k) && IN((k) + 1))
#define GRID_BAR(k) do { if (BOTH(k)) xcd_barrier(bar); } while (0)
#define REP(k) _Pragma("unroll") for (int rep_ = 0; rep_ < ((k) == MK_DOUBLE_PHASE ? 2 : 1); ++rep_)
    const int gw = vcu * 8 + wave, NGW = G * 8;

    if (IN(0)) REP(0) {
        FRESH_TID();
        unsigned char* ws = WSP();
        LAS float* scr = (LAS float*)(lds + wave * 16384);
        for (int it = gw; it < 2 * I_LAYER; it += NGW) {
            const int l = it >= I_LAYER ? 1 : 0; int r = it - l * I_LAYER;
            unsigned char* wl = ws + WS_W0 + (size_t)l * W_LAYER;
            if (r < I_IN) { const int kb = r / 320, nb = r % 320, d0 = nb * 32; cvt_item(P(1) + (size_t)l * D * NIN, NIN, win_src_col(d0), 32, (bf16_t*)(wl + OFF_WN), D, d0, kb * 64, scr, lane); continue; } r -= I_IN;
            if (r < I_Z) { cvt_item(P(1) + (size_t)l * D * NIN, NIN, SRC_ZLR, 16, (bf16_t*)(wl + OFF_WZ), D, 0, r * 64, scr, lane); continue; } r -= I_Z;
            if (r < I_O) { const int kb = r / 128, nb = r % 128; cvt_item(P(12) + (size_t)l * D * D, D, nb * 32, 32, (bf16_t*)(wl + OFF_WO), D, nb * 32, kb * 64, scr, lane); continue; } r -= I_O;
            if (r < I_UP) { const int kb = r / 688, nb = r % 688, d0 = nb * 32, src = ((d0 >> 7) & 1) * DFF + 128 * (d0 >> 8) + (d0 & 127);
                cvt_item(P(13) + (size_t)l * D * NUP, NUP, src, 32, (bf16_t*)(wl + OFF_WUP), D, d0, kb * 64, scr, lane); continue; } r -= I_UP;
            if (r < I_DN) { const int kb = r / 128, nb = r % 128; cvt_item(P(16) + (size_t)l * DFF * D, D, nb * 32, 32, (bf16_t*)(wl + OFF_WDN), DFF, nb * 32, kb * 64, scr, lane); continue; } r -= I_DN;
            { const int g = r >> 5, kb = (r >> 3) & 3, nb = r & 7; cvt_item(P(10) + ((size_t)l * 4 + g) * 65536, 256, nb * 32, 32, (bf16_t*)(wl + OFF_WP) + (size_t)g * 65536, 256, nb * 32, kb * 64, scr, lane); }
        }
        { const float* x = P(0); float* H = (float*)P(21); const float* g0 = P(17); bf16_t* HN = (bf16_t*)(ws + WS_HN);
          for (int m = gw; m < M; m += NGW) norm_row(x, H, nullptr, nullptr, g0, HN, m, lane); }
        GRID_BAR(0);
    }

    _Pragma("unroll") for (int l = 0; l < DEPTH; ++l) {
        const int pb = 1 + 10 * l;
        if (IN(pb + 0)) REP(pb + 0) {
            unsigned char* ws = WSP(); unsigned char* wl = ws + WS_W0 + (size_t)l * W_LAYER;
            const bf16_t* HN = (const bf16_t*)(ws + WS_HN);
            { pg8::Gemm g; g.A[0] = HN; g.Bt[0] = (const bf16_t*)(wl + OFF_WN); g.A[1] = (const bf16_t*)(wl + OFF_WT); g.Bt[1] = HN; g.lda = D; g.ldb = D; g.K = D;
              pg8::Order2 S; S.nM0 = M / 256; S.nN0 = UNW / 256; S.nM1 = UTW / 256; S.nN1 = M / 256; S.G = G; S.c = bx;
              pg8::EpiBf16 E; E.O[0] = (bf16_t*)(ws + WS_UN); E.ldc[0] = UNW; E.O[1] = (bf16_t*)(ws + WS_UT); E.ldc[1] = M;
              pg8::gemm_phase<pg8::EpiBf16, pg8::Order2, PG8_ALIGN, PG8_SP2>(lds, g, S, E); }
            FRESH_TID();
            for (int rb = bx; rb < M / 32; rb += G) zlr_rows(HN, (const bf16_t*)(wl + OFF_WZ), (float*)(ws + WS_ZLR), rb, lds, tid, wave, lane);
            for (int rb = bx; rb < M / 32; rb += G) knorm_rows((const bf16_t*)(ws + WS_UN), (unsigned*)(ws + WS_CTL) + CW_KMAX + l * 2048, rb, lds, tid);
            GRID_BAR(pb + 0);
        }
        if (IN(pb + 1)) REP(pb + 1) {
            FRESH_TID();
            unsigned char* ws = WSP(); unsigned char* gs = ws + WS_GLA;
            const bf16_t* UN = (const bf16_t*)(ws + WS_UN); const bf16_t* UT = (const bf16_t*)(ws + WS_UT); bf16_t* MIX = (bf16_t*)(ws + WS_MIX);
            { const float* w2 = P(2) + (size_t)l * 16 * 512; const float* bgt = P(3) + (size_t)l * 512; const float* ZLR = (const float*)(ws + WS_ZLR);
              FRESH_TID();
              for (int u = vcu; u < 512; u += G) gla::g1_unit(lds, UN, UT, ZLR, w2, bgt, gs, u, tid, wave, lane); }
            { const bf16_t* WP = (const bf16_t*)(ws + WS_W0 + (size_t)l * W_LAYER + OFF_WP); const float* psc = P(11) + (size_t)l * 1024;
              FRESH_TID();
              for (int pu = vcu; pu < 256; pu += G) pool_unit(lds, UN, WP, psc, MIX, pu, tid, wave, lane); }
            { const float lam_init = 0.8f - 0.6f * expf(-0.3f * (float)l);
              float lam = lam_of(P(4) + l * 128, P(5) + l * 128, P(6) + l * 128, P(7) + l * 128, lane, lam_init);
              lam = __uint_as_float(__builtin_amdgcn_readfirstlane(__float_as_uint(lam)));
              const float* gsub = P(8) + l * 256;
              FRESH_TID();
              unsigned* ctl = (unsigned*)(ws + WS_CTL);
              for (;;) {
                  if (tid == 0) MISC[16] = __hip_atomic_fetch_add(ctl + CW_QUEUE + l * 64, 1u, __ATOMIC_RELAXED, __HIP_MEMORY_SCOPE_AGENT);
                  __syncthreads();
                  const int idx = __builtin_amdgcn_readfirstlane((int)MISC[16]);
                  __syncthreads();
                  if (idx >= 512) break;
                  att::unit(lds, UN, UT, MIX, ctl + CW_KMAX + l * 2048, idx & 1, 7 - ((idx >> 1) & 7), 31 - (idx >> 4), lam, gsub, 1.f - lam_init, wave, lane); } }
            GRID_BAR(pb + 1);
        }
        if (IN(pb + 2)) REP(pb + 2) {
            FRESH_TID();
            unsigned char* gs = WSP() + WS_GLA;
            for (int p = vcu * 512 + tid; p < 131072; p += G * 512) gla::g2_scan(gs, p);
            GRID_BAR(pb + 2);
        }
        if (IN(pb + 3)) REP(pb + 3) {
            FRESH_TID();
            unsigned char* ws = WSP(); unsigned char* gs = ws + WS_GLA; const float* gg = P(9) + (size_t)l * 1024;
            for (int u = vcu; u < 512; u += G) gla::g3_unit(lds, (const bf16_t*)(ws + WS_UN), gs, gg, (bf16_t*)(ws + WS_MIX), u, tid, wave, lane);
            GRID_BAR(pb + 3);
        }
        if (IN(pb + 4)) REP(pb + 4) {
            unsigned char* ws = WSP(); unsigned char* wl = ws + WS_W0 + (size_t)l * W_LAYER;
            pg8::Gemm g; g.A[0] = (const bf16_t*)(ws + WS_MIX); g.Bt[0] = (const bf16_t*)(wl + OFF_WO); g.A[1] = g.A[0]; g.Bt[1] = g.Bt[0]; g.lda = D; g.ldb = D; g.K = D;
            pg8::Order2 S; S.nM0 = M / 256; S.nN0 = D / 256; S.nM1 = 0; S.nN1 = 1; S.G = G; S.c = bx;
            pg8::EpiBf16 E; E.O[0] = (bf16_t*)(ws + WS_Y); E.ldc[0] = D; E.O[1] = E.O[0]; E.ldc[1] = D;
            pg8::gemm_phase<pg8::EpiBf16, pg8::Order2, PG8_ALIGN, PG8_SP2>(lds, g, S, E);
            GRID_BAR(pb + 4);
        }
        if (IN(pb + 5)) {
            FRESH_TID();
            unsigned char* ws = WSP(); float* H = (float*)P(21); const bf16_t* Y = (const bf16_t*)(ws + WS_Y); const float* gp = P(18) + (size_t)l * D; const float* gn = P(19) + (size_t)l * D; bf16_t* HN = (bf16_t*)(ws + WS_HN);
            for (int m = gw; m < M; m += NGW) norm_row(nullptr, H, Y, gp, gn, HN, m, lane);
            GRID_BAR(pb + 5);
        }
        if (IN(pb + 6)) REP(pb + 6) {
            unsigned char* ws = WSP(); unsigned char* wl = ws + WS_W0 + (size_t)l * W_LAYER;
            pg8::Gemm g; g.A[0] = (const bf16_t*)(ws + WS_HN); g.Bt[0] = (const bf16_t*)(wl + OFF_WUP); g.A[1] = g.A[0]; g.Bt[1] = g.Bt[0]; g.lda = D; g.ldb = D; g.K = D;
            pg8::Order2 S; S.nM0 = M / 256; S.nN0 = NUP / 256; S.nM1 = 0; S.nN1 = 1; S.G = G; S.c = bx;
            pg8::EpiConvGlu E; E.F = (bf16_t*)(ws + WS_F); E.ZB = (float*)(ws + WS_ZB); E.wcv = P(14) + (size_t)l * 3 * NUP; E.bcv = P(15) + (size_t)l * NUP; E.halo = lds + 131072;
            pg8::gemm_phase<pg8::EpiConvGlu, pg8::Order2, PG8_ALIGN, PG8_SP2>(lds, g, S, E);
            GRID_BAR(pb + 6);
        }
        if (IN(pb + 7)) REP(pb + 7) {
            FRESH_TID();
            unsigned char* ws = WSP(); const float* wc = P(14) + (size_t)l * 3 * NUP; const float* bc = P(15) + (size_t)l * NUP;
            for (int it = vcu * 512 + tid; it < 30 * 2 * (DFF / 4); it += G * 512) fix_rows((const float*)(ws + WS_ZB), wc, bc, (bf16_t*)(ws + WS_F), it);
            GRID_BAR(pb + 7);
        }
        if (IN(pb + 8)) REP(pb + 8) {
            unsigned char* ws = WSP(); unsigned char* wl = ws + WS_W0 + (size_t)l * W_LAYER;
            pg8::Gemm g; g.A[0] = (const bf16_t*)(ws + WS_F); g.Bt[0] = (const bf16_t*)(wl + OFF_WDN); g.A[1] = g.A[0]; g.Bt[1] = g.Bt[0]; g.lda = DFF; g.ldb = DFF; g.K = DFF;
            pg8::Order2 S; S.nM0 = M / 256; S.nN0 = D / 256; S.nM1 = 0; S.nN1 = 1; S.G = G; S.c = bx;
            pg8::EpiBf16 E; E.O[0] = (bf16_t*)(ws + WS_Y); E.ldc[0] = D; E.O[1] = E.O[0]; E.ldc[1] = D;
            pg8::gemm_phase<pg8::EpiBf16, pg8::Order2, PG8_ALIGN, PG8_SP2>(lds, g, S, E);
            GRID_BAR(pb + 8);
        }
        if (IN(pb + 9)) {
            FRESH_TID();
            unsigned char* ws = WSP(); float* H = (float*)P(21); const bf16_t* Y = (const bf16_t*)(ws + WS_Y); const float* gp = P(20) + (size_t)l * D; const float* gn = l + 1 < DEPTH ? P(17) + (size_t)(l + 1) * D : nullptr; bf16_t* HN = (bf16_t*)(ws + WS_HN);
            for (int m = gw; m < M; m += NGW) norm_row(nullptr, H, Y, gp, gn, HN, m, lane);
            GRID_BAR(pb + 9);
        }
    }
#undef IN
#undef BOTH
#undef GRID_BAR
}

static int g_grid = 0;
template <int LO, int HI> static void launch_range(hipStream_t stream, const Args& a) {
    static bool attr = false;
    if (!attr) { if (hipFuncSetAttribute((const void*)fwd<LO, HI>, hipFuncAttributeMaxDynamicSharedMemorySize, LDS_BYTES) != hipSuccess) fprintf(stderr, "kernel_launch: hipFuncSetAttribute failed\n"); attr = true; }
    hipLaunchKernelGGL((fwd<LO, HI>), dim3(g_grid), dim3(512), LDS_BYTES, stream, a);
    const hipError_t le = hipPeekAtLastError();
    if (le != hipSuccess) fprintf(stderr, "kernel_launch: fwd launch [%d,%d) failed: %s\n", LO, HI, hipGetErrorName(le));
}
template <int P> static void launch_each(hipStream_t stream, const Args& a) { if constexpr (P < NPH) { launch_range<P, P + 1>(stream, a); launch_each<P + 1>(stream, a); } }
extern "C" void kernel_launch(void* const* d_in, const int* in_sizes, int n_in, void* d_out, int out_size, void* d_ws, size_t ws_size, hipStream_t stream) {
    if (n_in != 21 || ws_size < WS_END) { fprintf(stderr, "kernel_launch: unexpected n_in %d or ws %zu < %zu\n", n_in, ws_size, (size_t)WS_END); return; }
    if (g_grid == 0) {
        int dev = 0, cus = 0;
        if (hipGetDevice(&dev) != hipSuccess || hipDeviceGetAttribute(&cus, hipDeviceAttributeMultiprocessorCount, dev) != hipSuccess) { fprintf(stderr, "kernel_launch: device query failed\n"); g_grid = -1; return; }
        g_grid = cus;
    }
    if (g_grid < 0) return;
    (void)hipMemsetAsync((char*)d_ws + WS_CTL, 0, CTL_ZERO_BYTES, stream);
    Args a{};
    for (int i = 0; i < 21; ++i) a.in[i] = (const float*)d_in[i];
    a.out = (float*)d_out; a.ws = (unsigned char*)d_ws;
#if MK_ONE_LAUNCH
    launch_range<0, NPH>(stream, a);
#else
    launch_each<0>(stream, a);
#endif
}
```

Before: 6.627 ms.

## Fold pre-norm gains into weights and apply row rsqrt in GEMM epilogues

Pre-norm RMSNorm gains are folded into the W_in, W_z and W_up bf16 weights during conversion. The per-row rsqrt scale is stored in a small buffer and applied inside the GEMM epilogues (row or column scaling, plus the conv-GLU and zlr paths). The residual stream is now held in bf16 in the HN buffer instead of an fp32 H plus a separate normalized copy, which removes an fp32 read/write per row in the residual phases. This adds precision risk from the bf16 residual. It also restructures layers into a templated function and rebuilds the grid barrier state on each call.

```diff
diff --git a/kernel.hip b/kernel.hip
--- a/kernel.hip
+++ b/kernel.hip
@@ -256,6 +256,7 @@
 typedef float f32x2 __attribute__((ext_vector_type(2)));
 typedef GAS unsigned gu32;
 #define RLX_AGENT __ATOMIC_RELAXED, __HIP_MEMORY_SCOPE_AGENT
+constexpr size_t WS_RS = WS_DP + 12 * MiB;
 constexpr size_t WS_ZB = WS_DP;
 constexpr size_t OFF_WZ = 370 * MiB + 512 * 1024;
 constexpr int RING_BYTES = 141312, LDSCTL_OFF = RING_BYTES, MISC_OFF = LDSCTL_OFF + 320, LDS_BYTES = 147456;
@@ -353,16 +354,23 @@
 
 struct EpiBf16 {
     static constexpr bool PERM = true;
-    bf16_t* O[2]; int ldc[2];
+    bf16_t* O[2]; int ldc[2]; const float* rs;
     __device__ __forceinline__ void operator()(const f32x4 (&acc)[2][2][4][2], const Unit& u, int wr, int wc, int fr, int fq) const {
+        asm volatile("" : "+v"(fr), "+v"(fq));
         const int row0 = u.pm * BM + wr * 64 + fr, col0 = u.pn * BM + wc * 32 + 8 * fq;
         bf16_t* base = u.kind ? O[1] : O[0]; const int ld = u.kind ? ldc[1] : ldc[0];
+        f32x4 cs[2][2];
+#pragma unroll
+        for (int bj = 0; bj < 2; ++bj)
+#pragma unroll
+            for (int n = 0; n < 2; ++n) cs[bj][n] = (rs && u.kind) ? *(const f32x4*)(rs + col0 + bj * HALF + 4 * n) : (f32x4){1.f, 1.f, 1.f, 1.f};
 #pragma unroll
         for (int ai = 0; ai < 2; ++ai)
 #pragma unroll
-            for (int m = 0; m < 4; ++m) { bf16_t* rowp = base + (size_t)(row0 + ai * HALF + m * 16) * ld + col0;
-#pragma unroll
-                for (int bj = 0; bj < 2; ++bj) { const f32x4 v0 = acc[ai][bj][m][0], v1 = acc[ai][bj][m][1];
+            for (int m = 0; m < 4; ++m) { const int row = row0 + ai * HALF + m * 16; bf16_t* rowp = base + (size_t)row * ld + col0;
+                const float rsc = (rs && !u.kind) ? rs[row] : 1.f;
+#pragma unroll
+                for (int bj = 0; bj < 2; ++bj) { const f32x4 v0 = acc[ai][bj][m][0] * cs[bj][0] * rsc, v1 = acc[ai][bj][m][1] * cs[bj][1] * rsc;
                     u32x4 w; w.x = cvt_pk_bf16(v0[0], v0[1]); w.y = cvt_pk_bf16(v0[2], v0[3]); w.z = cvt_pk_bf16(v1[0], v1[1]); w.w = cvt_pk_bf16(v1[2], v1[3]);
                     *(u32x4*)(rowp + bj * HALF) = w; } }
     }
@@ -389,17 +397,23 @@
 __device__ __forceinline__ float gelu_tanh_e(float x) { const float u = 1.5957691216057308f * (x + 0.044715f * x * x * x); return x * __builtin_amdgcn_rcpf(1.f + __expf(-u)); }
 struct EpiConvGlu {
     static constexpr bool PERM = true;
-    bf16_t* F; float* ZB; const float* wcv; const float* bcv; LAS unsigned char* halo;
+    bf16_t* F; float* ZB; const float* wcv; const float* bcv; const float* rs; LAS unsigned char* halo;
     __device__ __forceinline__ void operator()(const f32x4 (&acc)[2][2][4][2], const Unit& u, int wr, int wc, int fr, int fq) const {
+        asm volatile("" : "+v"(fr), "+v"(fq));
         const int colt = wc * 32 + 8 * fq, ch = u.pn * 128 + colt;
         LAS float* HL = (LAS float*)halo;
+        float rsr[2][4];
+#pragma unroll
+        for (int ai = 0; ai < 2; ++ai)
+#pragma unroll
+            for (int m = 0; m < 4; ++m) rsr[ai][m] = rs[u.pm * BM + ai * HALF + wr * 64 + m * 16 + fr];
         if (fr >= 14) {
 #pragma unroll
             for (int ai = 0; ai < 2; ++ai) { const int blk = 2 * ai + wr;
 #pragma unroll
                 for (int bj = 0; bj < 2; ++bj)
 #pragma unroll
-                    for (int n = 0; n < 2; ++n) { const f32x4 v = acc[ai][bj][3][n];
+                    for (int n = 0; n < 2; ++n) { const f32x4 v = acc[ai][bj][3][n] * rsr[ai][3];
                         if (blk < 3) *(LAS f32x4*)(HL + ((blk + 1) * 2 + (fr - 14)) * 256 + bj * 128 + colt + 4 * n) = v;
                         else *(f32x4*)(ZB + ((size_t)u.pm * 4 + 2 + (fr - 14)) * NUP + bj * DFF + ch + 4 * n) = v; } }
         }
@@ -407,7 +421,7 @@
 #pragma unroll
             for (int bj = 0; bj < 2; ++bj)
 #pragma unroll
-                for (int n = 0; n < 2; ++n) *(f32x4*)(ZB + ((size_t)u.pm * 4 + fr) * NUP + bj * DFF + ch + 4 * n) = acc[0][bj][0][n];
+                for (int n = 0; n < 2; ++n) *(f32x4*)(ZB + ((size_t)u.pm * 4 + fr) * NUP + bj * DFF + ch + 4 * n) = acc[0][bj][0][n] * rsr[0][0];
         }
         asm volatile("s_waitcnt lgkmcnt(0)" ::: "memory"); __builtin_amdgcn_s_barrier(); asm volatile("" ::: "memory");
 #pragma unroll
@@ -428,14 +442,14 @@
                 for (int m = 0; m < 4; ++m) { float o[4];
 #pragma unroll
                     for (int j = 0; j < 4; ++j) {
-                        const float g0 = acc[ai][0][m][n][j], v0 = acc[ai][1][m][n][j];
+                        const float g0 = acc[ai][0][m][n][j] * rsr[ai][m], v0 = acc[ai][1][m][n][j] * rsr[ai][m];
                         const float g1 = dpp_ror1(fr == 15 ? pg[j] : g0), g2 = dpp_ror2(fr >= 14 ? pg[j] : g0);
                         const float v1 = dpp_ror1(fr == 15 ? pv[j] : v0), v2 = dpp_ror2(fr >= 14 ? pv[j] : v0);
                         const float gt = bg[j] + wg[0][j] * g2 + wg[1][j] * g1 + wg[2][j] * g0, vl = bv[j] + wv[0][j] * v2 + wv[1][j] * v1 + wv[2][j] * v0;
                         o[j] = gelu_tanh_e(gt) * vl; }
                     u32x2 w; w.x = cvt_pk_bf16(o[0], o[1]); w.y = cvt_pk_bf16(o[2], o[3]);
                     *(u32x2*)(F + (size_t)(u.pm * BM + ai * HALF + wr * 64 + m * 16 + fr) * DFF + ch + 4 * n) = w;
-                    pg = acc[ai][0][m][n]; pv = acc[ai][1][m][n]; }
+                    pg = acc[ai][0][m][n] * rsr[ai][m]; pv = acc[ai][1][m][n] * rsr[ai][m]; }
             }
         }
     }
@@ -867,15 +881,17 @@
 #define VM_WAIT() asm volatile("s_waitcnt vmcnt(0)" ::: "memory")
 __device__ __forceinline__ unsigned pk2(float lo, float hi) { return (unsigned)f2bf(lo) | ((unsigned)f2bf(hi) << 16); }
 
-__device__ __forceinline__ void cvt_item(const float* __restrict__ W, int ldw, int srccol, int nvalid, bf16_t* __restrict__ Wt, int K, int dstrow, int k0, LAS float* scr, int lane) {
+__device__ __forceinline__ void cvt_item(const float* __restrict__ W, int ldw, int srccol, int nvalid, bf16_t* __restrict__ Wt, int K, int dstrow, int k0, LAS float* scr, int lane, const float* gk = nullptr) {
     const int c = lane & 31;
 #pragma unroll 8
     for (int i = 0; i < 32; ++i) { const int kk = 2 * i + (lane >> 5); scr[kk * 33 + c] = (c < nvalid) ? W[(size_t)(k0 + kk) * ldw + srccol + c] : 0.f; }
     LDS_WAIT(); asm volatile("" ::: "memory");
     const int c8 = lane & 7;
+    f32x4 ga = {1.f, 1.f, 1.f, 1.f}, gb = {1.f, 1.f, 1.f, 1.f};
+    if (gk) { ga = *(const f32x4*)(gk + k0 + 8 * c8); gb = *(const f32x4*)(gk + k0 + 8 * c8 + 4); }
 #pragma unroll
     for (int j = 0; j < 4; ++j) { const int n = (lane >> 3) + 8 * j; const LAS float* s = scr + (8 * c8) * 33 + n;
-        u32x4 o; o.x = pk2(s[0 * 33], s[1 * 33]); o.y = pk2(s[2 * 33], s[3 * 33]); o.z = pk2(s[4 * 33], s[5 * 33]); o.w = pk2(s[6 * 33], s[7 * 33]);
+        u32x4 o; o.x = pk2(s[0 * 33] * ga[0], s[1 * 33] * ga[1]); o.y = pk2(s[2 * 33] * ga[2], s[3 * 33] * ga[3]); o.z = pk2(s[4 * 33] * gb[0], s[5 * 33] * gb[1]); o.w = pk2(s[6 * 33] * gb[2], s[7 * 33] * gb[3]);
         *(u32x4*)(Wt + (size_t)(dstrow + n) * K + k0 + 8 * c8) = o; }
     LDS_WAIT(); asm volatile("" ::: "memory");
 }
@@ -891,11 +907,14 @@
 }
 constexpr int I_IN = 64 * 320, I_Z = 64, I_O = 64 * 128, I_UP = 64 * 688, I_DN = 172 * 128, I_P = 128, I_LAYER = I_IN + I_Z + I_O + I_UP + I_DN + I_P;
 
-__device__ __forceinline__ void norm_row(const float* X, float* H, const bf16_t* Y, const float* gpost, const float* gnext, bf16_t* HN, int row, int lane) {
+__device__ __forceinline__ void res_row(const float* X, bf16_t* Hb, const bf16_t* Y, const float* gpost, float* RS, float* OUT, int row, int lane) {
     f32x4 hv[16];
-    const f32x4* src = (const f32x4*)((X ? X : H) + (size_t)row * D) + lane;
-#pragma unroll
-    for (int j = 0; j < 16; ++j) hv[j] = src[64 * j];
+    if (X) { const f32x4* src = (const f32x4*)(X + (size_t)row * D) + lane;
+#pragma unroll
+        for (int j = 0; j < 16; ++j) hv[j] = src[64 * j];
+    } else { const u32x2* src = (const u32x2*)(Hb + (size_t)row * D) + lane;
+#pragma unroll
+        for (int j = 0; j < 16; ++j) { const u32x2 w = src[64 * j]; hv[j] = (f32x4){__uint_as_float(w.x << 16), __uint_as_float(w.x & 0xffff0000u), __uint_as_float(w.y << 16), __uint_as_float(w.y & 0xffff0000u)}; } }
     if (Y) {
         const u32x2* yp = (const u32x2*)(Y + (size_t)row * D) + lane;
         f32x4 yv[16]; float s = 0.f;
@@ -905,24 +924,23 @@
 #pragma unroll
         for (int j = 0; j < 16; ++j) { const f32x4 g = ((const f32x4*)gpost)[lane + 64 * j]; hv[j] += yv[j] * rs * g; }
     }
-    if (X || Y) {
-        f32x4* hp = (f32x4*)(H + (size_t)row * D) + lane;
+    if (OUT) {
+        f32x4* hp = (f32x4*)(OUT + (size_t)row * D) + lane;
 #pragma unroll
         for (int j = 0; j < 16; ++j) hp[64 * j] = hv[j];
-    }
-    if (gnext) {
+    } else {
         float s = 0.f;
 #pragma unroll
         for (int j = 0; j < 16; ++j) s += hv[j].x * hv[j].x + hv[j].y * hv[j].y + hv[j].z * hv[j].z + hv[j].w * hv[j].w;
         const float rs = rsqrtf(wave_sum(s) * (1.f / D) + EPS);
-        u32x2* op = (u32x2*)(HN + (size_t)row * D) + lane;
-#pragma unroll
-        for (int j = 0; j < 16; ++j) { const f32x4 g = ((const f32x4*)gnext)[lane + 64 * j]; const f32x4 v = hv[j] * rs * g;
-            u32x2 o; o.x = cvt_pk_bf16(v.x, v.y); o.y = cvt_pk_bf16(v.z, v.w); op[64 * j] = o; }
-    }
-}
-
-__device__ __forceinline__ void zlr_rows(const bf16_t* HN, const bf16_t* WZ, float* ZLR, int rb, LAS unsigned char* lds, int tid, int wave, int lane) {
+        if (lane == 0) RS[row] = rs;
+        u32x2* op = (u32x2*)(Hb + (size_t)row * D) + lane;
+#pragma unroll
+        for (int j = 0; j < 16; ++j) { u32x2 o; o.x = cvt_pk_bf16(hv[j].x, hv[j].y); o.y = cvt_pk_bf16(hv[j].z, hv[j].w); op[64 * j] = o; }
+    }
+}
+
+__device__ __forceinline__ void zlr_rows(const bf16_t* HN, const bf16_t* WZ, const float* RS, float* ZLR, int rb, LAS unsigned char* lds, int tid, int wave, int lane) {
     const int r = lane & 31, h = lane >> 5;
     f32x16 acc;
 #pragma unroll
@@ -940,7 +958,7 @@
     { const int row = tid >> 4, n = tid & 15; float s = 0.f;
 #pragma unroll
       for (int w = 0; w < 8; ++w) s += red[(w * 32 + row) * 16 + n];
-      ZLR[(size_t)(rb * 32 + row) * 16 + n] = s; }
+      ZLR[(size_t)(rb * 32 + row) * 16 + n] = s * RS[rb * 32 + row]; }
     __syncthreads();
 }
 
@@ -1019,65 +1037,26 @@
     return (const void*)(const GAS void*)(((unsigned long long)hi << 32) | (unsigned long long)lo);
 }
 constexpr int ARGS_OFF = RING_BYTES + 1024;
-template <int LO, int HI> __global__ void __launch_bounds__(512, 2) fwd(Args args) {
-    extern __shared__ __attribute__((aligned(16))) unsigned char lds_raw[];
-    LAS unsigned char* lds = (LAS unsigned char*)lds_raw;
-    volatile LAS unsigned* MISC = (volatile LAS unsigned*)(lds + MISC_OFF);
-    volatile LAS unsigned* AP = (volatile LAS unsigned*)(lds + ARGS_OFF);
-    const int wave = __builtin_amdgcn_readfirstlane((int)threadIdx.x >> 6);
 #define FRESH_TID() int tid = threadIdx.x; asm volatile("" : "+v"(tid)); const int lane = tid & 63
 #define P(i) ((const float*)lds_ptr(AP, (i)))
 #define WSP() ((unsigned char*)lds_ptr(AP, 22))
-    const int G = gridDim.x; const int bx = blockIdx.x; const int vcu = (G % 8 == 0) ? (bx % 8) * (G / 8) + bx / 8 : bx;
-    constexpr int lo = LO, hi = HI;
-    for (int u = threadIdx.x; u < (LDS_BYTES - LDSCTL_OFF) / 4; u += 512) ((LAS unsigned*)(lds + LDSCTL_OFF))[u] = 0u;
-    __syncthreads();
-    if (threadIdx.x == 0) {
-        volatile LAS unsigned long long* A8 = (volatile LAS unsigned long long*)(lds + ARGS_OFF);
-#pragma unroll
-        for (int i = 0; i < 21; ++i) A8[i] = (unsigned long long)args.in[i];
-        A8[21] = (unsigned long long)args.out; A8[22] = (unsigned long long)args.ws;
-    }
-    __syncthreads();
-    XcdBarrier bar; bar.bar = (unsigned*)(WSP() + WS_CTL) + CW_BAR; bar.x = 0; bar.st = nullptr;
-    if (hi - lo > 1) bar = xcd_barrier_post((unsigned*)(WSP() + WS_CTL) + CW_BAR, MISC + 8);
 #define IN(k) (lo <= (k) && (k) < hi)
 #define BOTH(k) (IN(k) && IN((k) + 1))
-#define GRID_BAR(k) do { if (BOTH(k)) xcd_barrier(bar); } while (0)
+#define GRID_BAR(k) do { if (BOTH(k)) { XcdBarrier b_; b_.bar = (unsigned*)(WSP() + WS_CTL) + CW_BAR; b_.x = xb_xcc_id(); b_.st = MISC + 8; xcd_barrier(b_); } } while (0)
 #define REP(k) _Pragma("unroll") for (int rep_ = 0; rep_ < ((k) == MK_DOUBLE_PHASE ? 2 : 1); ++rep_)
-    const int gw = vcu * 8 + wave, NGW = G * 8;
-
-    if (IN(0)) REP(0) {
-        FRESH_TID();
-        unsigned char* ws = WSP();
-        LAS float* scr = (LAS float*)(lds + wave * 16384);
-        for (int it = gw; it < 2 * I_LAYER; it += NGW) {
-            const int l = it >= I_LAYER ? 1 : 0; int r = it - l * I_LAYER;
-            unsigned char* wl = ws + WS_W0 + (size_t)l * W_LAYER;
-            if (r < I_IN) { const int kb = r / 320, nb = r % 320, d0 = nb * 32; cvt_item(P(1) + (size_t)l * D * NIN, NIN, win_src_col(d0), 32, (bf16_t*)(wl + OFF_WN), D, d0, kb * 64, scr, lane); continue; } r -= I_IN;
-            if (r < I_Z) { cvt_item(P(1) + (size_t)l * D * NIN, NIN, SRC_ZLR, 16, (bf16_t*)(wl + OFF_WZ), D, 0, r * 64, scr, lane); continue; } r -= I_Z;
-            if (r < I_O) { const int kb = r / 128, nb = r % 128; cvt_item(P(12) + (size_t)l * D * D, D, nb * 32, 32, (bf16_t*)(wl + OFF_WO), D, nb * 32, kb * 64, scr, lane); continue; } r -= I_O;
-            if (r < I_UP) { const int kb = r / 688, nb = r % 688, d0 = nb * 32, src = ((d0 >> 7) & 1) * DFF + 128 * (d0 >> 8) + (d0 & 127);
-                cvt_item(P(13) + (size_t)l * D * NUP, NUP, src, 32, (bf16_t*)(wl + OFF_WUP), D, d0, kb * 64, scr, lane); continue; } r -= I_UP;
-            if (r < I_DN) { const int kb = r / 128, nb = r % 128; cvt_item(P(16) + (size_t)l * DFF * D, D, nb * 32, 32, (bf16_t*)(wl + OFF_WDN), DFF, nb * 32, kb * 64, scr, lane); continue; } r -= I_DN;
-            { const int g = r >> 5, kb = (r >> 3) & 3, nb = r & 7; cvt_item(P(10) + ((size_t)l * 4 + g) * 65536, 256, nb * 32, 32, (bf16_t*)(wl + OFF_WP) + (size_t)g * 65536, 256, nb * 32, kb * 64, scr, lane); }
-        }
-        { const float* x = P(0); float* H = (float*)P(21); const float* g0 = P(17); bf16_t* HN = (bf16_t*)(ws + WS_HN);
-          for (int m = gw; m < M; m += NGW) norm_row(x, H, nullptr, nullptr, g0, HN, m, lane); }
-        GRID_BAR(0);
-    }
-
-    _Pragma("unroll") for (int l = 0; l < DEPTH; ++l) {
+template <int l, int LO, int HI> __device__ __forceinline__ void layer_phases(LAS unsigned char* lds, volatile LAS unsigned* MISC, volatile LAS unsigned* AP, const int wave, const int G, const int bx, const int vcu, const int gw, const int NGW) {
+    constexpr int lo = LO, hi = HI;
+
         const int pb = 1 + 10 * l;
         if (IN(pb + 0)) REP(pb + 0) {
             unsigned char* ws = WSP(); unsigned char* wl = ws + WS_W0 + (size_t)l * W_LAYER;
             const bf16_t* HN = (const bf16_t*)(ws + WS_HN);
             { pg8::Gemm g; g.A[0] = HN; g.Bt[0] = (const bf16_t*)(wl + OFF_WN); g.A[1] = (const bf16_t*)(wl + OFF_WT); g.Bt[1] = HN; g.lda = D; g.ldb = D; g.K = D;
               pg8::Order2 S; S.nM0 = M / 256; S.nN0 = UNW / 256; S.nM1 = UTW / 256; S.nN1 = M / 256; S.G = G; S.c = bx;
-              pg8::EpiBf16 E; E.O[0] = (bf16_t*)(ws + WS_UN); E.ldc[0] = UNW; E.O[1] = (bf16_t*)(ws + WS_UT); E.ldc[1] = M;
+              pg8::EpiBf16 E; E.O[0] = (bf16_t*)(ws + WS_UN); E.ldc[0] = UNW; E.O[1] = (bf16_t*)(ws + WS_UT); E.ldc[1] = M; E.rs = (const float*)(ws + WS_RS);
               pg8::gemm_phase<pg8::EpiBf16, pg8::Order2, PG8_ALIGN, PG8_SP2>(lds, g, S, E); }
             FRESH_TID();
-            for (int rb = bx; rb < M / 32; rb += G) zlr_rows(HN, (const bf16_t*)(wl + OFF_WZ), (float*)(ws + WS_ZLR), rb, lds, tid, wave, lane);
+            for (int rb = bx; rb < M / 32; rb += G) zlr_rows(HN, (const bf16_t*)(wl + OFF_WZ), (const float*)(ws + WS_RS), (float*)(ws + WS_ZLR), rb, lds, tid, wave, lane);
             for (int rb = bx; rb < M / 32; rb += G) knorm_rows((const bf16_t*)(ws + WS_UN), (unsigned*)(ws + WS_CTL) + CW_KMAX + l * 2048, rb, lds, tid);
             GRID_BAR(pb + 0);
         }
@@ -1122,21 +1101,21 @@
             unsigned char* ws = WSP(); unsigned char* wl = ws + WS_W0 + (size_t)l * W_LAYER;
             pg8::Gemm g; g.A[0] = (const bf16_t*)(ws + WS_MIX); g.Bt[0] = (const bf16_t*)(wl + OFF_WO); g.A[1] = g.A[0]; g.Bt[1] = g.Bt[0]; g.lda = D; g.ldb = D; g.K = D;
             pg8::Order2 S; S.nM0 = M / 256; S.nN0 = D / 256; S.nM1 = 0; S.nN1 = 1; S.G = G; S.c = bx;
-            pg8::EpiBf16 E; E.O[0] = (bf16_t*)(ws + WS_Y); E.ldc[0] = D; E.O[1] = E.O[0]; E.ldc[1] = D;
+            pg8::EpiBf16 E; E.O[0] = (bf16_t*)(ws + WS_Y); E.ldc[0] = D; E.O[1] = E.O[0]; E.ldc[1] = D; E.rs = nullptr;
             pg8::gemm_phase<pg8::EpiBf16, pg8::Order2, PG8_ALIGN, PG8_SP2>(lds, g, S, E);
             GRID_BAR(pb + 4);
         }
         if (IN(pb + 5)) {
             FRESH_TID();
-            unsigned char* ws = WSP(); float* H = (float*)P(21); const bf16_t* Y = (const bf16_t*)(ws + WS_Y); const float* gp = P(18) + (size_t)l * D; const float* gn = P(19) + (size_t)l * D; bf16_t* HN = (bf16_t*)(ws + WS_HN);
-            for (int m = gw; m < M; m += NGW) norm_row(nullptr, H, Y, gp, gn, HN, m, lane);
+            unsigned char* ws = WSP(); const bf16_t* Y = (const bf16_t*)(ws + WS_Y); const float* gp = P(18) + (size_t)l * D; bf16_t* HN = (bf16_t*)(ws + WS_HN); float* RS = (float*)(ws + WS_RS);
+            for (int m = gw; m < M; m += NGW) res_row(nullptr, HN, Y, gp, RS, nullptr, m, lane);
             GRID_BAR(pb + 5);
         }
         if (IN(pb + 6)) REP(pb + 6) {
             unsigned char* ws = WSP(); unsigned char* wl = ws + WS_W0 + (size_t)l * W_LAYER;
             pg8::Gemm g; g.A[0] = (const bf16_t*)(ws + WS_HN); g.Bt[0] = (const bf16_t*)(wl + OFF_WUP); g.A[1] = g.A[0]; g.Bt[1] = g.Bt[0]; g.lda = D; g.ldb = D; g.K = D;
             pg8::Order2 S; S.nM0 = M / 256; S.nN0 = NUP / 256; S.nM1 = 0; S.nN1 = 1; S.G = G; S.c = bx;
-            pg8::EpiConvGlu E; E.F = (bf16_t*)(ws + WS_F); E.ZB = (float*)(ws + WS_ZB); E.wcv = P(14) + (size_t)l * 3 * NUP; E.bcv = P(15) + (size_t)l * NUP; E.halo = lds + 131072;
+            pg8::EpiConvGlu E; E.F = (bf16_t*)(ws + WS_F); E.ZB = (float*)(ws + WS_ZB); E.wcv = P(14) + (size_t)l * 3 * NUP; E.bcv = P(15) + (size_t)l * NUP; E.rs = (const float*)(ws + WS_RS); E.halo = lds + 131072;
             pg8::gemm_phase<pg8::EpiConvGlu, pg8::Order2, PG8_ALIGN, PG8_SP2>(lds, g, S, E);
             GRID_BAR(pb + 6);
         }
@@ -1150,20 +1129,60 @@
             unsigned char* ws = WSP(); unsigned char* wl = ws + WS_W0 + (size_t)l * W_LAYER;
             pg8::Gemm g; g.A[0] = (const bf16_t*)(ws + WS_F); g.Bt[0] = (const bf16_t*)(wl + OFF_WDN); g.A[1] = g.A[0]; g.Bt[1] = g.Bt[0]; g.lda = DFF; g.ldb = DFF; g.K = DFF;
             pg8::Order2 S; S.nM0 = M / 256; S.nN0 = D / 256; S.nM1 = 0; S.nN1 = 1; S.G = G; S.c = bx;
-            pg8::EpiBf16 E; E.O[0] = (bf16_t*)(ws + WS_Y); E.ldc[0] = D; E.O[1] = E.O[0]; E.ldc[1] = D;
+            pg8::EpiBf16 E; E.O[0] = (bf16_t*)(ws + WS_Y); E.ldc[0] = D; E.O[1] = E.O[0]; E.ldc[1] = D; E.rs = nullptr;
             pg8::gemm_phase<pg8::EpiBf16, pg8::Order2, PG8_ALIGN, PG8_SP2>(lds, g, S, E);
             GRID_BAR(pb + 8);
         }
         if (IN(pb + 9)) {
             FRESH_TID();
-            unsigned char* ws = WSP(); float* H = (float*)P(21); const bf16_t* Y = (const bf16_t*)(ws + WS_Y); const float* gp = P(20) + (size_t)l * D; const float* gn = l + 1 < DEPTH ? P(17) + (size_t)(l + 1) * D : nullptr; bf16_t* HN = (bf16_t*)(ws + WS_HN);
-            for (int m = gw; m < M; m += NGW) norm_row(nullptr, H, Y, gp, gn, HN, m, lane);
+            unsigned char* ws = WSP(); const bf16_t* Y = (const bf16_t*)(ws + WS_Y); const float* gp = P(20) + (size_t)l * D; bf16_t* HN = (bf16_t*)(ws + WS_HN); float* RS = (float*)(ws + WS_RS);
+            float* OUT = l + 1 < DEPTH ? nullptr : (float*)P(21);
+            for (int m = gw; m < M; m += NGW) res_row(nullptr, HN, Y, gp, RS, OUT, m, lane);
             GRID_BAR(pb + 9);
         }
     }
-#undef IN
-#undef BOTH
-#undef GRID_BAR
+template <int LO, int HI> __global__ void __launch_bounds__(512, 2) fwd(Args args) {
+    extern __shared__ __attribute__((aligned(16))) unsigned char lds_raw[];
+    LAS unsigned char* lds = (LAS unsigned char*)lds_raw;
+    volatile LAS unsigned* MISC = (volatile LAS unsigned*)(lds + MISC_OFF);
+    volatile LAS unsigned* AP = (volatile LAS unsigned*)(lds + ARGS_OFF);
+    const int wave = __builtin_amdgcn_readfirstlane((int)threadIdx.x >> 6);
+    const int G = gridDim.x; const int bx = blockIdx.x; const int vcu = (G % 8 == 0) ? (bx % 8) * (G / 8) + bx / 8 : bx;
+    constexpr int lo = LO, hi = HI;
+    for (int u = threadIdx.x; u < (LDS_BYTES - LDSCTL_OFF) / 4; u += 512) ((LAS unsigned*)(lds + LDSCTL_OFF))[u] = 0u;
+    __syncthreads();
+    if (threadIdx.x == 0) {
+        volatile LAS unsigned long long* A8 = (volatile LAS unsigned long long*)(lds + ARGS_OFF);
+#pragma unroll
+        for (int i = 0; i < 21; ++i) A8[i] = (unsigned long long)args.in[i];
+        A8[21] = (unsigned long long)args.out; A8[22] = (unsigned long long)args.ws;
+    }
+    __syncthreads();
+    if (hi - lo > 1) (void)xcd_barrier_post((unsigned*)(WSP() + WS_CTL) + CW_BAR, MISC + 8);
+    const int gw = vcu * 8 + wave, NGW = G * 8;
+
+    if (IN(0)) REP(0) {
+        FRESH_TID();
+        unsigned char* ws = WSP();
+        LAS float* scr = (LAS float*)(lds + wave * 16384);
+        for (int it = gw; it < 2 * I_LAYER; it += NGW) {
+            const int l = it >= I_LAYER ? 1 : 0; int r = it - l * I_LAYER;
+            unsigned char* wl = ws + WS_W0 + (size_t)l * W_LAYER;
+            if (r < I_IN) { const int kb = r / 320, nb = r % 320, d0 = nb * 32; cvt_item(P(1) + (size_t)l * D * NIN, NIN, win_src_col(d0), 32, (bf16_t*)(wl + OFF_WN), D, d0, kb * 64, scr, lane, P(17) + (size_t)l * D); continue; } r -= I_IN;
+            if (r < I_Z) { cvt_item(P(1) + (size_t)l * D * NIN, NIN, SRC_ZLR, 16, (bf16_t*)(wl + OFF_WZ), D, 0, r * 64, scr, lane, P(17) + (size_t)l * D); continue; } r -= I_Z;
+            if (r < I_O) { const int kb = r / 128, nb = r % 128; cvt_item(P(12) + (size_t)l * D * D, D, nb * 32, 32, (bf16_t*)(wl + OFF_WO), D, nb * 32, kb * 64, scr, lane); continue; } r -= I_O;
+            if (r < I_UP) { const int kb = r / 688, nb = r % 688, d0 = nb * 32, src = ((d0 >> 7) & 1) * DFF + 128 * (d0 >> 8) + (d0 & 127);
+                cvt_item(P(13) + (size_t)l * D * NUP, NUP, src, 32, (bf16_t*)(wl + OFF_WUP), D, d0, kb * 64, scr, lane, P(19) + (size_t)l * D); continue; } r -= I_UP;
+            if (r < I_DN) { const int kb = r / 128, nb = r % 128; cvt_item(P(16) + (size_t)l * DFF * D, D, nb * 32, 32, (bf16_t*)(wl + OFF_WDN), DFF, nb * 32, kb * 64, scr, lane); continue; } r -= I_DN;
+            { const int g = r >> 5, kb = (r >> 3) & 3, nb = r & 7; cvt_item(P(10) + ((size_t)l * 4 + g) * 65536, 256, nb * 32, 32, (bf16_t*)(wl + OFF_WP) + (size_t)g * 65536, 256, nb * 32, kb * 64, scr, lane); }
+        }
+        { const float* x = P(0); bf16_t* HN = (bf16_t*)(ws + WS_HN); float* RS = (float*)(ws + WS_RS);
+          for (int m = gw; m < M; m += NGW) res_row(x, HN, nullptr, nullptr, RS, nullptr, m, lane); }
+        GRID_BAR(0);
+    }
+
+    layer_phases<0, LO, HI>(lds, MISC, AP, wave, G, bx, vcu, gw, NGW);
+    layer_phases<1, LO, HI>(lds, MISC, AP, wave, G, bx, vcu, gw, NGW);
 }
 
 static int g_grid = 0;
```

Result: faster. 6.466 ms (-2.4%).
